# Optimization experiments

Hardware: AMD Instinct MI355X
Metric: run time of the kernel (lower is better)

The kernel has to match this reference:

```python
"""Hybrid streaming encoder trunk: one inference step, DEPTH layers, one set of weights for two request groups.

Each layer (pre-norm, adaLN conditioning from a per-sequence vector c):
  (sh1, sc1, g1, sh2, sc2, g2) = silu(c) @ ada_w + ada_b
  h = RMSNorm(x) * (1 + sc1) + sh1 ;  z = h @ w_in  (columns partitioned among 4 head groups)
  A  Conformer conv module: GLU -> causal depthwise conv (w=31) -> per-token group norm (8 groups) -> swish -> pointwise
  B  chunk-band attention: each 64-frame chunk attends to itself + previous 8 chunks, 8 heads x 64,
     learned per-head bias indexed by clipped relative distance (clip 128)
  C  multi-scale trailing mean pooling (windows 2/4/8/16, cumulative-sum form) minus token, per-group linear, per-channel scale
  D  chunked spatial gating: u * (W_s v + b) over 128-position chunks, 4 groups, lower-triangular W_s
  x = x + g1 * (concat(A, B, C, D) @ w_out)
  h2 = RMSNorm(x) * (1 + sc2) + sh2 ;  x = x + g2 * SwiGLU(h2)
Final RMSNorm.

Inputs:
  x_prompt (BATCH, SEQ, D_MODEL), x_sample (DEC_BATCH, DEC_SEQ, D_MODEL)
  c_prompt (BATCH, D_MODEL), c_sample (DEC_BATCH, D_MODEL)
  cache_conv (DEPTH, DEC_BATCH, CONV_W-1, D_CONV)   last 30 GLU output rows (depthwise-conv input)
  cache_k, cache_v (DEPTH, DEC_BATCH, KV_LEN, N_HEADS, HEAD_DIM), KV_LEN = min(BAND_PAST=512, PAST_LEN)
  cache_pool (DEPTH, DEC_BATCH, POOL_HIST=15, D_POOL)  last 15 pooling input rows
  then all weights (stacked over DEPTH).
Returned tuple:
  y_prompt (BATCH, SEQ, D_MODEL), y_sample (DEC_BATCH, DEC_SEQ, D_MODEL),
  conv_state_prompt (DEPTH, BATCH, 30, D_CONV), conv_state_sample (DEPTH, DEC_BATCH, 30, D_CONV),
  k_rows_prompt, v_rows_prompt (DEPTH, BATCH, min(512, SEQ), N_HEADS, HEAD_DIM),
  k_rows_sample, v_rows_sample (DEPTH, DEC_BATCH, DEC_SEQ, N_HEADS, HEAD_DIM),
  pool_state_prompt (DEPTH, BATCH, 15, D_POOL), pool_state_sample (DEPTH, DEC_BATCH, 15, D_POOL),
  sg_v_rows_sample (DEPTH, DEC_BATCH, DEC_SEQ, D_SG)
"""
import jax
import jax.numpy as jnp
from jax import lax

D_MODEL = 2048
BATCH = 4
SEQ = 8192
DEPTH = 4
DEC_BATCH = 8
DEC_SEQ = 32
PAST_LEN = 2048

CHUNK = 64
D_MIX = D_MODEL
EPS = 1e-6
NEG_INF = -1e30
D_CONV = D_MIX // 4
CONV_W = 31
CONV_GROUPS = 8
D_ATT = D_MIX // 4
N_HEADS = 8
HEAD_DIM = D_ATT // N_HEADS
BAND_CHUNKS = 8
BAND_PAST = BAND_CHUNKS * CHUNK
BAND_LEN = (BAND_CHUNKS + 1) * CHUNK
REL_CLIP = 128
D_POOL = D_MIX // 4
POOL_WINDOWS = (2, 4, 8, 16)
POOL_GROUP = D_POOL // 4
POOL_HIST = 15
D_SG = D_MIX // 4
SG_CHUNK = 128
SG_GROUPS = 4
SG_GROUP = D_SG // SG_GROUPS
D_FF = -(-8 * D_MODEL // (3 * 256)) * 256
D_IN = 2 * D_CONV + 3 * D_ATT + D_POOL + 2 * D_SG
IN_SPLITS = (D_CONV, 2 * D_CONV, 2 * D_CONV + D_ATT, 2 * D_CONV + 2 * D_ATT,
             2 * D_CONV + 3 * D_ATT, 2 * D_CONV + 3 * D_ATT + D_POOL,
             2 * D_CONV + 3 * D_ATT + D_POOL + D_SG)


def rms_norm(x, g):
    xf = x.astype(jnp.float32)
    y = xf * lax.rsqrt(jnp.mean(xf * xf, axis=-1, keepdims=True) + EPS)
    return (y * g).astype(x.dtype)


def group_norm(x, g, b, groups):
    shp = x.shape
    xf = x.astype(jnp.float32).reshape(shp[:-1] + (groups, shp[-1] // groups))
    mu = jnp.mean(xf, axis=-1, keepdims=True)
    var = jnp.mean(jnp.square(xf - mu), axis=-1, keepdims=True)
    y = ((xf - mu) * lax.rsqrt(var + EPS)).reshape(shp)
    return (y * g + b).astype(x.dtype)


def conv_module(za, zg, hist, conv_w, conv_b, gn_g, gn_b, conv_pw):
    u = za * jax.nn.sigmoid(zg)
    ext = jnp.concatenate([hist.astype(u.dtype), u], axis=1)
    y = lax.conv_general_dilated(ext, conv_w[:, None, :], window_strides=(1,), padding='VALID',
                                 dimension_numbers=('NWC', 'WIO', 'NWC'),
                                 feature_group_count=D_CONV) + conv_b
    y = jax.nn.silu(group_norm(y, gn_g, gn_b, CONV_GROUPS)) @ conv_pw
    return y, ext[:, -(CONV_W - 1):]


def band_attn_prompt(q, k, v, rel_bias):
    B, T, H, Dh = q.shape
    nc = T // CHUNK
    qc = q.reshape(B, nc, CHUNK, H, Dh)
    pad = jnp.zeros((B, BAND_PAST, H, Dh), k.dtype)
    kp = jnp.concatenate([pad, k], axis=1).reshape(B, nc + BAND_CHUNKS, CHUNK, H, Dh)
    vp = jnp.concatenate([pad, v], axis=1).reshape(B, nc + BAND_CHUNKS, CHUNK, H, Dh)
    idx = jnp.arange(nc)[:, None] + jnp.arange(BAND_CHUNKS + 1)[None, :]
    kb = kp[:, idx].reshape(B, nc, BAND_LEN, H, Dh)
    vb = vp[:, idx].reshape(B, nc, BAND_LEN, H, Dh)
    j = jnp.arange(BAND_LEN)
    i = jnp.arange(CHUNK)
    rel = jnp.clip(j[None, :] - BAND_PAST - i[:, None], -REL_CLIP, REL_CLIP) + REL_CLIP
    bias = rel_bias[:, rel].astype(jnp.float32)
    valid = j[None, :] >= (BAND_CHUNKS - jnp.arange(nc))[:, None] * CHUNK
    s = jnp.einsum('bnqhd,bnkhd->bnhqk', qc, kb, preferred_element_type=jnp.float32) * (Dh ** -0.5) + bias
    s = jnp.where(valid[None, :, None, None, :], s, NEG_INF)
    p = jax.nn.softmax(s, axis=-1).astype(v.dtype)
    o = jnp.einsum('bnhqk,bnkhd->bnqhd', p, vb)
    return o.reshape(B, T, H * Dh)


def band_attn_sample(q, k, v, k_cache, v_cache, rel_bias):
    B, T, H, Dh = q.shape
    L = k_cache.shape[1]
    kk = jnp.concatenate([k_cache.astype(k.dtype), k], axis=1)
    vv = jnp.concatenate([v_cache.astype(v.dtype), v], axis=1)
    kpos = jnp.arange(L + T) - L
    rel = jnp.clip(kpos[None, :] - jnp.arange(T)[:, None], -REL_CLIP, REL_CLIP) + REL_CLIP
    bias = rel_bias[:, rel].astype(jnp.float32)
    s = jnp.einsum('bqhd,bkhd->bhqk', q, kk, preferred_element_type=jnp.float32) * (Dh ** -0.5) + bias
    p = jax.nn.softmax(s, axis=-1).astype(v.dtype)
    o = jnp.einsum('bhqk,bkhd->bqhd', p, vv)
    return o.reshape(B, T, H * Dh)


def pool_mixer(p, hist, pos0, pool_w, pool_scale):
    B, T, C = p.shape
    ext = jnp.concatenate([hist.astype(p.dtype), p], axis=1)
    extf = ext.astype(jnp.float32)
    cs = jnp.concatenate([jnp.zeros((B, 1, C), jnp.float32), lax.cumsum(extf, axis=1)], axis=1)
    pos = pos0 + jnp.arange(T)
    outs = []
    for gi, w in enumerate(POOL_WINDOWS):
        sl = slice(gi * POOL_GROUP, (gi + 1) * POOL_GROUP)
        win = cs[:, POOL_HIST + 1:POOL_HIST + 1 + T, sl] - cs[:, POOL_HIST + 1 - w:POOL_HIST + 1 - w + T, sl]
        cnt = jnp.minimum(w, pos + 1).astype(jnp.float32)[None, :, None]
        outs.append(win / cnt - extf[:, POOL_HIST:, sl])
    m = jnp.concatenate(outs, axis=-1).reshape(B, T, len(POOL_WINDOWS), POOL_GROUP).astype(p.dtype)
    y = jnp.einsum('btgc,gcd->btgd', m, pool_w).reshape(B, T, C) * pool_scale
    return y, ext[:, -POOL_HIST:]


def spatial_gating(u, v, ln_g, ln_b, sg_w, sg_b):
    B, T, C = v.shape
    vn = group_norm(v, ln_g, ln_b, 1)
    L = min(T, SG_CHUNK)
    n = T // L
    vc = vn.reshape(B, n, L, SG_GROUPS, SG_GROUP)
    w = sg_w[:, :L, :L] * jnp.tril(jnp.ones((L, L), sg_w.dtype))
    s = jnp.einsum('gij,bnjgc->bnigc', w, vc) + sg_b[:, :L].T[None, None, :, :, None]
    return u * s.reshape(B, T, C), vn


def trunk_layer(x, c, lp, conv_hist, pool_hist, k_cache, v_cache, pos0):
    (ada_w, ada_b, n1, n2, w_in, conv_w, conv_b, gn_g, gn_b, conv_pw, rel_bias,
     pool_w, pool_scale, sg_g, sg_bn, sg_w, sg_b, w_out, wg, wu, wd) = lp
    B, T, _ = x.shape
    mod = (jax.nn.silu(c) @ ada_w + ada_b)[:, None, :]
    sh1, sc1, g1, sh2, sc2, g2 = jnp.split(mod, 6, axis=-1)
    h = rms_norm(x, n1) * (1 + sc1) + sh1
    z = h @ w_in
    za, zg, zq, zk, zv, zp, zu, zs = jnp.split(z, IN_SPLITS, axis=-1)
    if conv_hist is None:
        conv_hist = jnp.zeros((B, CONV_W - 1, D_CONV), x.dtype)
        pool_hist = jnp.zeros((B, POOL_HIST, D_POOL), x.dtype)
    ya, conv_state = conv_module(za, zg, conv_hist, conv_w, conv_b, gn_g, gn_b, conv_pw)
    q = zq.reshape(B, T, N_HEADS, HEAD_DIM)
    k = zk.reshape(B, T, N_HEADS, HEAD_DIM)
    v = zv.reshape(B, T, N_HEADS, HEAD_DIM)
    if k_cache is None:
        yb = band_attn_prompt(q, k, v, rel_bias)
        k_rows, v_rows = k[:, -BAND_PAST:], v[:, -BAND_PAST:]
    else:
        yb = band_attn_sample(q, k, v, k_cache, v_cache, rel_bias)
        k_rows, v_rows = k, v
    yc, pool_state = pool_mixer(zp, pool_hist, pos0, pool_w, pool_scale)
    yd, sg_v = spatial_gating(zu, zs, sg_g, sg_bn, sg_w, sg_b)
    mix = jnp.concatenate([ya, yb, yc, yd], axis=-1) @ w_out
    x = x + g1 * mix
    h2 = rms_norm(x, n2) * (1 + sc2) + sh2
    x = x + g2 * ((jax.nn.silu(h2 @ wg) * (h2 @ wu)) @ wd)
    return x, (conv_state, k_rows, v_rows, pool_state, sg_v)


def setup_inputs(seed: int = 0) -> dict:
    key = jax.random.key(seed)
    ks = iter(jax.random.split(key, 40))

    def nrm(shape, s):
        return jax.random.normal(next(ks), shape, jnp.float32) * s

    kv_len = min(BAND_PAST, PAST_LEN)
    return {
        'x_prompt': nrm((BATCH, SEQ, D_MODEL), 1.0),
        'x_sample': nrm((DEC_BATCH, DEC_SEQ, D_MODEL), 1.0),
        'c_prompt': nrm((BATCH, D_MODEL), 1.0),
        'c_sample': nrm((DEC_BATCH, D_MODEL), 1.0),
        'cache_conv': nrm((DEPTH, DEC_BATCH, CONV_W - 1, D_CONV), 0.5),
        'cache_k': nrm((DEPTH, DEC_BATCH, kv_len, N_HEADS, HEAD_DIM), 1.0),
        'cache_v': nrm((DEPTH, DEC_BATCH, kv_len, N_HEADS, HEAD_DIM), 1.0),
        'cache_pool': nrm((DEPTH, DEC_BATCH, POOL_HIST, D_POOL), 1.0),
        'ada_w': nrm((DEPTH, D_MODEL, 6 * D_MODEL), 0.5 * D_MODEL ** -0.5),
        'ada_b': nrm((DEPTH, 6 * D_MODEL), 0.02),
        'norm1_g': 1.0 + nrm((DEPTH, D_MODEL), 0.02),
        'norm2_g': 1.0 + nrm((DEPTH, D_MODEL), 0.02),
        'w_in': nrm((DEPTH, D_MODEL, D_IN), D_MODEL ** -0.5),
        'conv_w': nrm((DEPTH, CONV_W, D_CONV), CONV_W ** -0.5),
        'conv_b': nrm((DEPTH, D_CONV), 0.02),
        'conv_gn_g': 1.0 + nrm((DEPTH, D_CONV), 0.02),
        'conv_gn_b': nrm((DEPTH, D_CONV), 0.02),
        'conv_pw': nrm((DEPTH, D_CONV, D_CONV), D_CONV ** -0.5),
        'rel_bias': nrm((DEPTH, N_HEADS, 2 * REL_CLIP + 1), 0.5),
        'pool_w': nrm((DEPTH, len(POOL_WINDOWS), POOL_GROUP, POOL_GROUP), POOL_GROUP ** -0.5),
        'pool_scale': 1.0 + nrm((DEPTH, D_POOL), 0.1),
        'sg_ln_g': 1.0 + nrm((DEPTH, D_SG), 0.02),
        'sg_ln_b': nrm((DEPTH, D_SG), 0.02),
        'sg_w': nrm((DEPTH, SG_GROUPS, SG_CHUNK, SG_CHUNK), 0.5 * SG_CHUNK ** -0.5),
        'sg_b': 1.0 + nrm((DEPTH, SG_GROUPS, SG_CHUNK), 0.1),
        'w_out': nrm((DEPTH, D_MIX, D_MODEL), D_MIX ** -0.5),
        'ffn_gate': nrm((DEPTH, D_MODEL, D_FF), D_MODEL ** -0.5),
        'ffn_up': nrm((DEPTH, D_MODEL, D_FF), D_MODEL ** -0.5),
        'ffn_down': nrm((DEPTH, D_FF, D_MODEL), D_FF ** -0.5),
        'final_g': 1.0 + nrm((D_MODEL,), 0.02),
    }


def reference(x_prompt, x_sample, c_prompt, c_sample, cache_conv, cache_k, cache_v, cache_pool,
              ada_w, ada_b, norm1_g, norm2_g, w_in, conv_w, conv_b, conv_gn_g, conv_gn_b, conv_pw,
              rel_bias, pool_w, pool_scale, sg_ln_g, sg_ln_b, sg_w, sg_b, w_out,
              ffn_gate, ffn_up, ffn_down, final_g):
    xp, xs = x_prompt, x_sample
    conv_p, conv_s, kp_l, vp_l, ks_l, vs_l, pool_p, pool_s, sgv_s = [], [], [], [], [], [], [], [], []
    for l in range(DEPTH):
        lp = (ada_w[l], ada_b[l], norm1_g[l], norm2_g[l], w_in[l], conv_w[l], conv_b[l],
              conv_gn_g[l], conv_gn_b[l], conv_pw[l], rel_bias[l], pool_w[l], pool_scale[l],
              sg_ln_g[l], sg_ln_b[l], sg_w[l], sg_b[l], w_out[l], ffn_gate[l], ffn_up[l], ffn_down[l])
        xp, (cp, kr, vr, pp, _) = trunk_layer(xp, c_prompt, lp, None, None, None, None, 0)
        xs, (cs_, ksr, vsr, ps, sgv) = trunk_layer(xs, c_sample, lp, cache_conv[l], cache_pool[l],
                                                   cache_k[l], cache_v[l], PAST_LEN)
        conv_p.append(cp)
        kp_l.append(kr)
        vp_l.append(vr)
        pool_p.append(pp)
        conv_s.append(cs_)
        ks_l.append(ksr)
        vs_l.append(vsr)
        pool_s.append(ps)
        sgv_s.append(sgv)
    y_prompt = rms_norm(xp, final_g)
    y_sample = rms_norm(xs, final_g)
    return (y_prompt, y_sample,
            jnp.stack(conv_p), jnp.stack(conv_s),
            jnp.stack(kp_l), jnp.stack(vp_l), jnp.stack(ks_l), jnp.stack(vs_l),
            jnp.stack(pool_p), jnp.stack(pool_s), jnp.stack(sgv_s))
```

## Files before the change

### kernel.hip

```cpp
#include <hip/hip_runtime.h>
#include <cstdio>
#include <cstdint>

#ifndef MK_ONE_LAUNCH
#define MK_ONE_LAUNCH 1
#endif

constexpr int DM = 2048, SEQ = 8192, NBP = 4, MP = NBP * SEQ, NBS = 8, TS = 32, MS = NBS * TS, MT = MP + MS, NPANEL = MT / 256;
constexpr int DIN = 4096, DFF = 5632, DC = 512, NL = 4, NMOD = 6 * DM, NBT = NBP + NBS;
constexpr int ZW = 3584, ZU = 0, ZQ = 512, ZK = 1024, ZV = 1536, ZP = 2048, ZSU = 2560, ZSV = 3072;
constexpr int MIXW = 2048, MIX_A = 0, MIX_B = 512, MIX_C = 1024, MIX_D = 1536;
constexpr float EPS = 1e-6f, LOG2E = 1.4426950408889634f, QSCALE = 0.125f * LOG2E;
constexpr int KSPLIT = 16;
constexpr size_t O_YP = 0, O_YS = O_YP + (size_t)MP * DM, O_CONVP = O_YS + (size_t)MS * DM, O_CONVS = O_CONVP + (size_t)NL * NBP * 30 * DC,
    O_KP = O_CONVS + (size_t)NL * NBS * 30 * DC, O_VP = O_KP + (size_t)NL * NBP * 512 * 512, O_KS = O_VP + (size_t)NL * NBP * 512 * 512,
    O_VS = O_KS + (size_t)NL * NBS * TS * 512, O_POOLP = O_VS + (size_t)NL * NBS * TS * 512, O_POOLS = O_POOLP + (size_t)NL * NBP * 15 * DC,
    O_SGV = O_POOLS + (size_t)NL * NBS * 15 * DC, O_END = O_SGV + (size_t)NL * NBS * TS * DC;
static_assert(O_END == 78700544, "output size");
enum { I_XP = 0, I_XS, I_CP, I_CS, I_CCONV, I_CK, I_CV, I_CPOOL, I_ADAW, I_ADAB, I_N1, I_N2, I_WIN, I_CONVW, I_CONVB, I_GNG, I_GNB, I_CPW, I_RELB,
       I_POOLW, I_POOLS, I_SGG, I_SGB, I_SGW, I_SGBIAS, I_WOUT, I_WG, I_WU, I_WD, I_FING, N_IN };
static_assert(N_IN == 30, "30 inputs");

constexpr size_t MiB = 1u << 20;
constexpr size_t WS_CTL = 0, CTL_ZERO_BYTES = 1 * MiB;
constexpr size_t WS_MOD = 1 * MiB;
constexpr size_t WS_MODP = 4 * MiB;
constexpr size_t WS_W = 40 * MiB;
constexpr size_t LW_WIN = 0, LW_WOUT = 16 * MiB, LW_WGU = 24 * MiB, LW_WD = 68 * MiB, LW_CPW = 90 * MiB, LW_PWD = LW_CPW + 512 * 1024, LW_SGW = 91 * MiB, LW = 91 * MiB + 256 * 1024;
constexpr size_t WS_H = WS_W + NL * LW;
constexpr size_t WS_Z = WS_H + (size_t)MT * DM * 2;
constexpr size_t WS_MIX = WS_Z + (size_t)MT * ZW * 2;
constexpr size_t WS_HID = WS_Z;
constexpr size_t WS_CAPM = WS_MIX + (size_t)MT * MIXW * 2;
constexpr size_t WS_END = WS_CAPM + (size_t)2 * MT * DC * 2;
static_assert(WS_HID + (size_t)MT * DFF * 2 <= WS_CAPM, "HID overlay");
static_assert((size_t)NL * 12 * NMOD * 4 <= 3 * MiB && (size_t)KSPLIT * NL * 12 * NMOD * 4 <= 36 * MiB, "mod buffers");
constexpr int CW_BAR = 4096;

constexpr int RING_BYTES = 131072;
constexpr int LDSCTL_OFF = RING_BYTES, MISC_OFF = LDSCTL_OFF + 320;
constexpr int LDS_BYTES = 147456;
constexpr int NWAVES = 8;

#define GAS __attribute__((address_space(1)))
#define LAS __attribute__((address_space(3)))
typedef unsigned short bf16;
typedef unsigned v4u __attribute__((ext_vector_type(4)));
typedef unsigned v2u __attribute__((ext_vector_type(2)));
typedef float f32x4 __attribute__((ext_vector_type(4)));
typedef float f32x2 __attribute__((ext_vector_type(2)));
typedef float f32x16 __attribute__((ext_vector_type(16)));
typedef short bf16x8 __attribute__((ext_vector_type(8)));
typedef __bf16 bf16x2_t __attribute__((ext_vector_type(2)));
typedef GAS unsigned gu32;
#define RLX_AGENT __ATOMIC_RELAXED, __HIP_MEMORY_SCOPE_AGENT
#define LDS_WAIT() asm volatile("s_waitcnt lgkmcnt(0)" ::: "memory")
#define VM_WAIT() asm volatile("s_waitcnt vmcnt(0)" ::: "memory")

__device__ __forceinline__ unsigned pk2(float lo, float hi) { f32x2 v = {lo, hi}; bf16x2_t b = __builtin_convertvector(v, bf16x2_t); return __builtin_bit_cast(unsigned, b); }
__device__ __forceinline__ float bflo(unsigned u) { return __uint_as_float(u << 16); }
__device__ __forceinline__ float bfhi(unsigned u) { return __uint_as_float(u & 0xffff0000u); }
__device__ __forceinline__ float bf2f(bf16 h) { return __uint_as_float((unsigned)h << 16); }
__device__ __forceinline__ float fast_exp2(float x) { return __builtin_amdgcn_exp2f(x); }
__device__ __forceinline__ float fast_rcp(float x) { return __builtin_amdgcn_rcpf(x); }
__device__ __forceinline__ float sigmoidf_(float x) { return fast_rcp(1.0f + fast_exp2(-x * LOG2E)); }
__device__ __forceinline__ float siluf_(float x) { return x * sigmoidf_(x); }
__device__ __forceinline__ float wave_sum(float v) {
#pragma unroll
    for (int o = 1; o < 64; o <<= 1) v += __shfl_xor(v, o);
    return v;
}
__device__ __forceinline__ int batch_of_row(int row) { return row < MP ? (row >> 13) : NBP + ((row - MP) >> 5); }

namespace pg8 {
#define PG8_LAS __attribute__((address_space(3)))
typedef unsigned short bf16_t;
typedef short bf16x8 __attribute__((ext_vector_type(8)));
typedef float f32x4 __attribute__((ext_vector_type(4)));
typedef unsigned u32x4 __attribute__((ext_vector_type(4)));
constexpr int BM = 256, BK = 64, HALF = 128, HTB = HALF * BK * 2  , STAGE_BYTES = 8 * HTB, NXCD = 8, WGM = 8;

__host__ __device__ __forceinline__ int lds_byte(int r, int c) { const int st = (r >> 4) * 2 + (c >> 5), rr = r & 15, cc = c & 31, ob = rr * 64 + cc * 2; return st * 1024 + (ob ^ (((ob >> 9) & 1) << 5)); }
__host__ __device__ __forceinline__ void stage_rc(int b, int& R, int& C) { const int st = b / 1024, sb = b % 1024, swz = sb ^ (((sb >> 9) & 1) << 5); R = (st >> 1) * 16 + swz / 64; C = (st & 1) * 32 + (swz % 64) / 2; }
__host__ __device__ __forceinline__ int perm32(int rho) { const int n = rho >> 4, i = rho & 15; return 8 * (i >> 2) + 4 * n + (i & 3); }

struct Unit { int pm, pn; };
struct Gemm { const bf16_t* A; const bf16_t* Bt; int M, N, K; };

struct StaticOrder {
    int nM, nN, nwg, G, c;
    __host__ __device__ void init(int M, int N, int G_, int c_) { nM = M / BM; nN = N / BM; nwg = nM * nN; G = G_; c = c_; }
    __host__ __device__ bool next(int i, Unit& u) const {
        const long L = (long)i * G + c; if (L >= nwg) return false;
        int wgid = (int)L; { const int q = nwg / NXCD, r = nwg % NXCD, xcd = wgid % NXCD, off = wgid / NXCD; wgid = (xcd < r ? xcd * (q + 1) : r * (q + 1) + (xcd - r) * q) + off; }
        const int nig = WGM * nN, gid = wgid / nig, fm = gid * WGM, gsz = (nM - fm) < WGM ? (nM - fm) : WGM;
        u.pm = fm + ((wgid % nig) % gsz); u.pn = (wgid % nig) / gsz; return true;
    }
    __device__ __forceinline__ void a_ready(const Unit&) const {}
    __device__ __forceinline__ void done(const Unit&) const {}
};
__device__ __forceinline__ unsigned cvt_pk_bf16(float lo, float hi) { return ::pk2(lo, hi); }
struct EpiZ {
    static constexpr bool PERM = true, AFTER_DRAIN = false;
    bf16_t* Z;
    __device__ __forceinline__ void operator()(const f32x4 (&acc)[2][2][4][2], const Unit& u, int wr, int wc, int fr, int fq) const {
        const int row0 = u.pm * BM + wr * 64 + fr;
        if (u.pn < 4) {
            const int col0 = 128 * u.pn + wc * 32 + 8 * fq;
#pragma unroll
            for (int ai = 0; ai < 2; ++ai)
#pragma unroll
                for (int m = 0; m < 4; ++m) { bf16_t* rowp = Z + (size_t)(row0 + ai * HALF + m * 16) * ::ZW + col0;
                    const f32x4 a0 = acc[ai][0][m][0], a1 = acc[ai][0][m][1], g0 = acc[ai][1][m][0], g1 = acc[ai][1][m][1];
                    u32x4 w; w.x = cvt_pk_bf16(a0[0] * ::sigmoidf_(g0[0]), a0[1] * ::sigmoidf_(g0[1])); w.y = cvt_pk_bf16(a0[2] * ::sigmoidf_(g0[2]), a0[3] * ::sigmoidf_(g0[3]));
                    w.z = cvt_pk_bf16(a1[0] * ::sigmoidf_(g1[0]), a1[1] * ::sigmoidf_(g1[1])); w.w = cvt_pk_bf16(a1[2] * ::sigmoidf_(g1[2]), a1[3] * ::sigmoidf_(g1[3]));
                    *(u32x4*)rowp = w; }
        } else {
            const float sc = (u.pn < 6) ? ::QSCALE : 1.0f;
            const int col0 = 512 + 256 * (u.pn - 4) + wc * 32 + 8 * fq;
#pragma unroll
            for (int ai = 0; ai < 2; ++ai)
#pragma unroll
                for (int m = 0; m < 4; ++m) { bf16_t* rowp = Z + (size_t)(row0 + ai * HALF + m * 16) * ::ZW + col0;
#pragma unroll
                    for (int bj = 0; bj < 2; ++bj) { const f32x4 v0 = acc[ai][bj][m][0] * sc, v1 = acc[ai][bj][m][1] * sc;
                        u32x4 w; w.x = cvt_pk_bf16(v0[0], v0[1]); w.y = cvt_pk_bf16(v0[2], v0[3]); w.z = cvt_pk_bf16(v1[0], v1[1]); w.w = cvt_pk_bf16(v1[2], v1[3]);
                        *(u32x4*)(rowp + bj * HALF) = w; } }
        }
    }
};
struct EpiMix2 {
    static constexpr bool PERM = true, AFTER_DRAIN = false;
    bf16_t* MIX;
    __device__ __forceinline__ void operator()(const f32x4 (&acc)[2][2][4][2], const Unit& u, int wr, int wc, int fr, int fq) const {
        const int which = u.pn >> 1, pm = u.pm - which * ::NPANEL;
        const int row0 = pm * BM + wr * 64 + fr, col0 = which * 1024 + (u.pn & 1) * 256 + wc * 32 + 8 * fq;
#pragma unroll
        for (int ai = 0; ai < 2; ++ai)
#pragma unroll
            for (int m = 0; m < 4; ++m) { bf16_t* rowp = MIX + (size_t)(row0 + ai * HALF + m * 16) * ::MIXW + col0;
#pragma unroll
                for (int bj = 0; bj < 2; ++bj) { const f32x4 v0 = acc[ai][bj][m][0], v1 = acc[ai][bj][m][1];
                    u32x4 w; w.x = cvt_pk_bf16(v0[0], v0[1]); w.y = cvt_pk_bf16(v0[2], v0[3]); w.z = cvt_pk_bf16(v1[0], v1[1]); w.w = cvt_pk_bf16(v1[2], v1[3]);
                    *(u32x4*)(rowp + bj * HALF) = w; } }
    }
};
struct EpiRes {
    static constexpr bool PERM = false, AFTER_DRAIN = false;
    float* X; const float* gate;
    __device__ __forceinline__ void operator()(const f32x4 (&acc)[2][2][4][2], const Unit& u, int wr, int wc, int fr, int fq) const {
        const int col0 = u.pn * BM + wc * 32 + 4 * fq;
#pragma unroll
        for (int ai = 0; ai < 2; ++ai)
#pragma unroll
            for (int m = 0; m < 4; ++m) { const int row = u.pm * BM + ai * HALF + wr * 64 + m * 16 + fr;
                const float* gp = gate + (size_t)::batch_of_row(row) * ::NMOD + col0; float* xp = X + (size_t)row * ::DM + col0;
#pragma unroll
                for (int bj = 0; bj < 2; ++bj)
#pragma unroll
                    for (int n = 0; n < 2; ++n) { const f32x4 g = *(const f32x4*)(gp + bj * HALF + n * 16); f32x4 x = *(const f32x4*)(xp + bj * HALF + n * 16);
                        x = x + g * acc[ai][bj][m][n]; *(f32x4*)(xp + bj * HALF + n * 16) = x; } }
    }
};
struct EpiSwi {
    static constexpr bool PERM = true, AFTER_DRAIN = false;
    bf16_t* HID;
    __device__ __forceinline__ void operator()(const f32x4 (&acc)[2][2][4][2], const Unit& u, int wr, int wc, int fr, int fq) const {
        const int row0 = u.pm * BM + wr * 64 + fr, col0 = 128 * u.pn + wc * 32 + 8 * fq;
#pragma unroll
        for (int ai = 0; ai < 2; ++ai)
#pragma unroll
            for (int m = 0; m < 4; ++m) { bf16_t* rowp = HID + (size_t)(row0 + ai * HALF + m * 16) * ::DFF + col0;
                const f32x4 g0 = acc[ai][0][m][0], g1 = acc[ai][0][m][1], u0 = acc[ai][1][m][0], u1 = acc[ai][1][m][1];
                u32x4 w; w.x = cvt_pk_bf16(::siluf_(g0[0]) * u0[0], ::siluf_(g0[1]) * u0[1]); w.y = cvt_pk_bf16(::siluf_(g0[2]) * u0[2], ::siluf_(g0[3]) * u0[3]);
                w.z = cvt_pk_bf16(::siluf_(g1[0]) * u1[0], ::siluf_(g1[1]) * u1[1]); w.w = cvt_pk_bf16(::siluf_(g1[2]) * u1[2], ::siluf_(g1[3]) * u1[3]);
                *(u32x4*)rowp = w; }
    }
};
struct Mix2Order {
    int G, c;
    __device__ __forceinline__ bool next(int i, Unit& u) const {
        const int L = i * G + c; if (L >= 4 * ::NPANEL) return false;
        const int which = L / (2 * ::NPANEL), rem = L % (2 * ::NPANEL);
        u.pm = which * ::NPANEL + (rem >> 1); u.pn = which * 2 + (rem & 1); return true;
    }
    __device__ __forceinline__ void a_ready(const Unit&) const {}
    __device__ __forceinline__ void done(const Unit&) const {}
};

template <class Epi, class Sched, bool ALIGN_EPI = false, bool SP2 = false>
__device__ __forceinline__ void gemm_phase(PG8_LAS unsigned char* lds, const Gemm g, const Sched& S, const Epi& E) {
    int tid_ = threadIdx.x; asm volatile("" : "+v"(tid_));
    const int tid = tid_, wid = __builtin_amdgcn_readfirstlane(tid >> 6), lane = tid & 63, wr = wid >> 2, wc = wid & 3, fr = lane & 15, fq = lane >> 4;
    const int K = g.K, nt = K / BK;
    unsigned voffA[2], voffB[2];
#pragma unroll
    for (int i = 0; i < 2; ++i) { int R, C; stage_rc(tid * 16 + i * 8192, R, C); const int Rb = Epi::PERM ? ((R & ~31) + perm32(R & 31)) : R;
        voffA[i] = (unsigned)(R * K + C) * 2u; voffB[i] = (unsigned)(Rb * K + C) * 2u; }
    const size_t kstep = (size_t)(BK * 2);
    const size_t hstep = (size_t)HALF * K * 2;
    const size_t tstep = 2 * hstep;
    const unsigned ldsw = (unsigned)wid * 1024u;
    const int aoff = lds_byte(wr * 64 + fr, fq * 8), boff = lds_byte(wc * 32 + fr, fq * 8);
#define PG8_SA(b, h) (((b) * 2 + (h)) * HTB)
#define PG8_SB(b, h) ((4 + (b) * 2 + (h)) * HTB)
#define PG8_STAGE(bufoff, gbase, voff) do { _Pragma("unroll") for (int _i = 0; _i < 2; ++_i) \
        __builtin_amdgcn_global_load_lds((const unsigned*)((const char*)(gbase) + (voff)[_i]), (PG8_LAS unsigned*)(lds + (bufoff) + ldsw + _i * 8192), 16, 0, 0); } while (0)
#define PG8_LDA(dst, b, h) do { _Pragma("unroll") for (int m = 0; m < 4; ++m) _Pragma("unroll") for (int k = 0; k < 2; ++k) dst[m][k] = *(const PG8_LAS bf16x8*)(lds + PG8_SA(b, h) + aoff + m * 2048 + k * 1024); } while (0)
#define PG8_LDB(dst, b, h) do { _Pragma("unroll") for (int n = 0; n < 2; ++n) _Pragma("unroll") for (int k = 0; k < 2; ++k) dst[n][k] = *(const PG8_LAS bf16x8*)(lds + PG8_SB(b, h) + boff + n * 2048 + k * 1024); } while (0)
#define PG8_MMA(ai, bj, At, Bt) do { __builtin_amdgcn_s_setprio(1); _Pragma("unroll") for (int m = 0; m < 4; ++m) _Pragma("unroll") for (int n = 0; n < 2; ++n) _Pragma("unroll") for (int k = 0; k < 2; ++k) \
        acc[ai][bj][m][n] = __builtin_amdgcn_mfma_f32_16x16x32_bf16(Bt[n][k], At[m][k], acc[ai][bj][m][n], 0, 0, 0); __builtin_amdgcn_s_setprio(0); } while (0)
#define PG8_WAIT_V(n) asm volatile("s_waitcnt vmcnt(" #n ")" ::: "memory")
#define PG8_WAIT_L(n) asm volatile("s_waitcnt lgkmcnt(" #n ")" ::: "memory")
#define PG8_BAR __builtin_amdgcn_s_barrier()
#define PG8_SCHED __builtin_amdgcn_sched_barrier(0)
    Unit cur, nxt; int ui = 0;
    if (!S.next(0, cur)) return;
    f32x4 acc[2][2][4][2];
#pragma unroll
    for (int a = 0; a < 2; ++a)
#pragma unroll
        for (int b = 0; b < 2; ++b)
#pragma unroll
            for (int m = 0; m < 4; ++m)
#pragma unroll
                for (int n = 0; n < 2; ++n) acc[a][b][m][n] = (f32x4){0.f, 0.f, 0.f, 0.f};
    bf16x8 At[4][2], B0[2][2], B1[2][2];
    const char* cA = (const char*)g.A + (size_t)cur.pm * tstep; const char* cB = (const char*)g.Bt + (size_t)cur.pn * tstep;
    S.a_ready(cur);
    if constexpr (SP2) {
        PG8_STAGE(PG8_SB(0, 0), cB, voffB); PG8_STAGE(PG8_SB(0, 1), cB + hstep, voffB); PG8_STAGE(PG8_SA(0, 0), cA, voffA); PG8_STAGE(PG8_SA(0, 1), cA + hstep, voffA);
        if (wr == 1) PG8_BAR;
        PG8_WAIT_V(2); PG8_BAR;
        PG8_STAGE(PG8_SB(1, 0), cB + kstep, voffB); PG8_STAGE(PG8_SA(1, 0), cA + kstep, voffA); PG8_STAGE(PG8_SB(1, 1), cB + hstep + kstep, voffB);
        PG8_WAIT_V(6); PG8_BAR;
    } else {
        PG8_STAGE(PG8_SB(0, 0), cB, voffB); PG8_STAGE(PG8_SA(0, 0), cA, voffA); PG8_STAGE(PG8_SB(0, 1), cB + hstep, voffB); PG8_STAGE(PG8_SA(0, 1), cA + hstep, voffA);
        if (wr == 1) PG8_BAR;
        PG8_WAIT_V(4); PG8_BAR;
        PG8_STAGE(PG8_SB(1, 0), cB + kstep, voffB); PG8_STAGE(PG8_SA(1, 0), cA + kstep, voffA); PG8_STAGE(PG8_SB(1, 1), cB + hstep + kstep, voffB);
        PG8_WAIT_V(6); PG8_BAR;
    }
    for (;;) {
        const bool has_next = S.next(ui + 1, nxt);
        const char* nA = has_next ? (const char*)g.A + (size_t)nxt.pm * tstep : cA; const char* nB = has_next ? (const char*)g.Bt + (size_t)nxt.pn * tstep : cB;
        for (int t = 0; t < nt; t += 2) {
            const bool last = (t == nt - 2);
            const char* a1 = cA + (size_t)(t + 1) * kstep;
            const char* a2 = last ? nA : cA + (size_t)(t + 2) * kstep; const char* b2 = last ? nB : cB + (size_t)(t + 2) * kstep;
            const char* a3 = a2 + kstep; const char* b3 = b2 + kstep;
            if (last && has_next) S.a_ready(nxt);
            if constexpr (SP2) {
            PG8_LDB(B0, 0, 0); PG8_LDB(B1, 0, 1); PG8_SCHED; PG8_LDA(At, 0, 0); PG8_STAGE(PG8_SA(1, 1), a1 + hstep, voffA);
            PG8_WAIT_V(8); PG8_WAIT_L(0); PG8_BAR; PG8_MMA(0, 0, At, B0); PG8_MMA(0, 1, At, B1); PG8_BAR; PG8_SCHED;
            PG8_LDA(At, 0, 1); PG8_STAGE(PG8_SB(0, 0), b2, voffB); PG8_STAGE(PG8_SB(0, 1), b2 + hstep, voffB); PG8_STAGE(PG8_SA(0, 0), a2, voffA);
            PG8_WAIT_V(8); PG8_WAIT_L(0); PG8_BAR; PG8_MMA(1, 0, At, B0); PG8_MMA(1, 1, At, B1); PG8_BAR; PG8_SCHED;
            PG8_LDB(B0, 1, 0); PG8_LDB(B1, 1, 1); PG8_SCHED; PG8_LDA(At, 1, 0); PG8_STAGE(PG8_SA(0, 1), a2 + hstep, voffA);
            PG8_WAIT_V(8); PG8_WAIT_L(0); PG8_BAR; PG8_MMA(0, 0, At, B0); PG8_MMA(0, 1, At, B1); PG8_BAR; PG8_SCHED;
            PG8_LDA(At, 1, 1); PG8_STAGE(PG8_SB(1, 0), b3, voffB); PG8_STAGE(PG8_SB(1, 1), b3 + hstep, voffB); PG8_STAGE(PG8_SA(1, 0), a3, voffA);
            PG8_WAIT_V(8); PG8_WAIT_L(0); PG8_BAR; PG8_MMA(1, 0, At, B0); PG8_MMA(1, 1, At, B1); PG8_BAR; PG8_SCHED;
            } else {
            PG8_LDB(B0, 0, 0); PG8_SCHED; PG8_LDA(At, 0, 0); PG8_STAGE(PG8_SA(1, 1), a1 + hstep, voffA);
            PG8_WAIT_L(8); PG8_BAR; PG8_WAIT_L(0); PG8_MMA(0, 0, At, B0); PG8_BAR; PG8_SCHED;
            PG8_LDB(B1, 0, 1); PG8_STAGE(PG8_SB(0, 0), b2, voffB);
            PG8_BAR; PG8_WAIT_L(0); PG8_MMA(0, 1, At, B1); PG8_BAR;
            PG8_LDA(At, 0, 1); PG8_STAGE(PG8_SA(0, 0), a2, voffA);
            PG8_BAR; PG8_WAIT_L(0); PG8_MMA(1, 0, At, B0); PG8_BAR; PG8_SCHED;
            PG8_STAGE(PG8_SB(0, 1), b2 + hstep, voffB);
            PG8_WAIT_V(6); PG8_BAR; PG8_MMA(1, 1, At, B1); PG8_BAR;
            PG8_LDB(B0, 1, 0); PG8_SCHED; PG8_LDA(At, 1, 0); PG8_STAGE(PG8_SA(0, 1), a2 + hstep, voffA);
            PG8_WAIT_L(8); PG8_BAR; PG8_WAIT_L(0); PG8_MMA(0, 0, At, B0); PG8_BAR; PG8_SCHED;
            PG8_LDB(B1, 1, 1); PG8_STAGE(PG8_SB(1, 0), b3, voffB);
            PG8_BAR; PG8_WAIT_L(0); PG8_MMA(0, 1, At, B1); PG8_BAR;
            PG8_LDA(At, 1, 1); PG8_STAGE(PG8_SA(1, 0), a3, voffA);
            PG8_BAR; PG8_WAIT_L(0); PG8_MMA(1, 0, At, B0); PG8_BAR; PG8_SCHED;
            PG8_STAGE(PG8_SB(1, 1), b3 + hstep, voffB);
            PG8_WAIT_V(6); PG8_BAR; PG8_MMA(1, 1, At, B1); PG8_BAR;
            }
        }
        if constexpr (ALIGN_EPI) { if (wr == 0) PG8_BAR; }
        if constexpr (!Epi::AFTER_DRAIN) { E(acc, cur, wr, wc, fr, fq); S.done(cur); }
        if (!has_next) break;
#pragma unroll
        for (int a = 0; a < 2; ++a)
#pragma unroll
            for (int b = 0; b < 2; ++b)
#pragma unroll
                for (int m = 0; m < 4; ++m)
#pragma unroll
                    for (int n = 0; n < 2; ++n) acc[a][b][m][n] = (f32x4){0.f, 0.f, 0.f, 0.f};
        cur = nxt; cA = nA; cB = nB; ++ui;
        if constexpr (ALIGN_EPI) { if (wr == 1) PG8_BAR; }
    }
    PG8_WAIT_V(0);
    if constexpr (!ALIGN_EPI) { if (wr == 0) PG8_BAR; }
    PG8_BAR;
    if constexpr (Epi::AFTER_DRAIN) { E.fused(acc, cur, wr, wc, fr, fq, lds, wid, lane); S.done(cur); }
#undef PG8_SA
#undef PG8_SB
#undef PG8_STAGE
#undef PG8_LDA
#undef PG8_LDB
#undef PG8_MMA
#undef PG8_WAIT_V
#undef PG8_WAIT_L
#undef PG8_BAR
#undef PG8_SCHED
}
}
#define XB_TMO      128
#define XB_XCNT(j)  (256  + 64 * (j))
#define XB_XSUB(j)  (1280 + 64 * (j))
#define XB_XGEN(j)  (2304 + 64 * (j))
#define XB_TOP      3328
#define XB_TOPGEN   3392
#define XCD_BAR_WORDS 3456
#define XB_SPIN_CAP (1u << 18)

__device__ __forceinline__ unsigned xb_ld(unsigned* p)              { return __hip_atomic_load(p, __ATOMIC_RELAXED, __HIP_MEMORY_SCOPE_AGENT); }
__device__ __forceinline__ unsigned xb_add(unsigned* p, unsigned v) { return __hip_atomic_fetch_add(p, v, __ATOMIC_RELAXED, __HIP_MEMORY_SCOPE_AGENT); }
__device__ __forceinline__ unsigned xb_xcc_id() { return (unsigned)__builtin_amdgcn_s_getreg((3 << 11) | 20) & 0xFu; }
#define XB_SPIN(cond, bar) do { unsigned _sp = 0; while (cond) { __builtin_amdgcn_s_sleep(1); \
    if ((++_sp & 255u) == 0u) { if (xb_ld(&(bar)[XB_TMO])) break; if (_sp > XB_SPIN_CAP) { atomicAdd(&(bar)[XB_TMO], 1u); break; } } } } while (0)

struct XcdBarrier {
    unsigned* bar; unsigned x;
    volatile LAS unsigned* st;
};

__device__ __forceinline__ XcdBarrier xcd_barrier_post(unsigned* bar, volatile LAS unsigned* st) {
    XcdBarrier b; b.bar = bar; b.x = xb_xcc_id(); b.st = st;
    if (threadIdx.x == 0) (void)xb_add(&bar[XB_XCNT(b.x)], 1u);
    return b;
}
__device__ __forceinline__ void xcd_barrier_complete(unsigned* bar, unsigned x, unsigned& nloc, unsigned& nx) {
    const unsigned G = gridDim.x * gridDim.y * gridDim.z;
    unsigned sum, cnt, mine, sp = 0u;
    for (;;) {
        sum = 0u; cnt = 0u; mine = 0u;
#pragma unroll
        for (unsigned j = 0; j < 16; ++j) { const unsigned c = xb_ld(&bar[XB_XCNT(j)]); sum += c; cnt += (c > 0u) ? 1u : 0u; mine = (j == x) ? c : mine; }
        if (sum == G) break;
        __builtin_amdgcn_s_sleep(1);
        if ((++sp & 255u) == 0u) { if (xb_ld(&bar[XB_TMO])) break; if (sp > XB_SPIN_CAP) { atomicAdd(&bar[XB_TMO], 1u); break; } }
    }
    nloc = mine > 0u ? mine : 1u; nx = cnt > 0u ? cnt : 1u;
}

__device__ __forceinline__ void xcd_barrier(const XcdBarrier& b) {
    asm volatile("s_waitcnt vmcnt(0)" ::: "memory");
    __syncthreads();
    if (threadIdx.x == 0) {
        unsigned* bar = b.bar;
        __builtin_amdgcn_s_waitcnt(0);
        unsigned nloc = b.st[0], nx = b.st[1];
        if (nloc == 0u) { xcd_barrier_complete(bar, b.x, nloc, nx); b.st[0] = nloc; b.st[1] = nx; }
        const unsigned old = xb_add(&bar[XB_XSUB(b.x)], 1u);
        const unsigned gen = old / nloc;
        if (old + 1u == (gen + 1u) * nloc) {
            __builtin_amdgcn_fence(__ATOMIC_RELEASE, "agent");
            asm volatile("s_waitcnt vmcnt(0)" ::: "memory");
            const unsigned og = xb_add(&bar[XB_TOP], 1u);
            const unsigned tg = og / nx;
            if (og + 1u == (tg + 1u) * nx) xb_add(&bar[XB_TOPGEN], 1u);
            else XB_SPIN(xb_ld(&bar[XB_TOPGEN]) == tg, bar);
            __builtin_amdgcn_fence(__ATOMIC_ACQUIRE, "agent");
            xb_add(&bar[XB_XGEN(b.x)], 1u);
            asm volatile("s_waitcnt vmcnt(0)" ::: "memory");
        } else {
            XB_SPIN(xb_ld(&bar[XB_XGEN(b.x)]) == gen, bar);
            __builtin_amdgcn_fence(__ATOMIC_ACQUIRE, "agent");
            asm volatile("s_waitcnt vmcnt(0)" ::: "memory");
        }
    }
    __syncthreads();
}
struct Args { const float* in[N_IN]; float* out; unsigned char* ws; int ph_lo, ph_hi, pad0, pad1; };
static_assert(sizeof(Args) == (N_IN + 2) * 8 + 16, "Args has no padding");
struct DevArgs { const GAS float* in[N_IN]; GAS float* out; GAS unsigned char* ws; int ph_lo, ph_hi, pad0, pad1; };
static_assert(sizeof(DevArgs) == sizeof(Args), "DevArgs mirrors Args");
typedef const __attribute__((address_space(4))) DevArgs* KArgs;
#define INP(i) ((const float*)F.ka->in[i])
struct Frame {
    LAS unsigned char* lds;
    int tid, lane, wave, vcu, G;
    KArgs ka;
    float* out; unsigned char* ws;
};
__device__ __forceinline__ const float* modp(const Frame& F, int layer) { return (const float*)(F.ws + WS_MOD) + (size_t)layer * 12 * NMOD; }
__device__ __forceinline__ unsigned char* lw(const Frame& F, int layer) { return F.ws + WS_W + (size_t)layer * LW; }

__device__ __forceinline__ void transpose_item(const float* W, int K, int N, bf16* WT, int k0, int n0, int orow0, LAS float* scr, int lane) {
#pragma unroll 8
    for (int i = 0; i < 32; ++i) { const int kk = 2 * i + (lane >> 5); scr[kk * 33 + (lane & 31)] = W[(size_t)(k0 + kk) * N + n0 + (lane & 31)]; }
    LDS_WAIT(); asm volatile("" ::: "memory");
    const int c = lane & 7;
#pragma unroll
    for (int j = 0; j < 4; ++j) { const int n = (lane >> 3) + 8 * j; const LAS float* s = scr + (8 * c) * 33 + n;
        v4u o; o.x = pk2(s[0 * 33], s[1 * 33]); o.y = pk2(s[2 * 33], s[3 * 33]); o.z = pk2(s[4 * 33], s[5 * 33]); o.w = pk2(s[6 * 33], s[7 * 33]);
        *(GAS v4u*)(WT + (size_t)(orow0 + n) * K + k0 + 8 * c) = o; }
    LDS_WAIT(); asm volatile("" ::: "memory");
}
__device__ __forceinline__ void p0a_phase(Frame& F) {
    const int gw = F.vcu * NWAVES + F.wave, NGW = F.G * NWAVES, gt = F.vcu * (NWAVES * 64) + F.tid, NGT = F.G * NWAVES * 64;
    {
        LAS float* sil = (LAS float*)F.lds;
        for (int i = F.tid; i < 12 * DM; i += NWAVES * 64) { const int b = i / DM, k = i % DM;
            const float c = b < NBP ? INP(I_CP)[b * DM + k] : INP(I_CS)[(b - NBP) * DM + k]; sil[k * 12 + b] = siluf_(c); }
        __syncthreads();
        constexpr int KC = DM / KSPLIT, NCB = NMOD / 256;
        float* part = (float*)(F.ws + WS_MODP);
        for (int it = gw; it < NL * KSPLIT * NCB; it += NGW) {
            const int l = it / (KSPLIT * NCB), ks = (it / NCB) % KSPLIT, cb = it % NCB, col = cb * 256 + 4 * F.lane;
            const GAS f32x4* wp = (const GAS f32x4*)(INP(I_ADAW) + ((size_t)l * DM + ks * KC) * NMOD + col);
            f32x4 acc[12];
#pragma unroll
            for (int b = 0; b < 12; ++b) acc[b] = (f32x4){0.f, 0.f, 0.f, 0.f};
#pragma unroll 4
            for (int k = 0; k < KC; ++k) { const f32x4 wv = wp[(size_t)k * (NMOD / 4)];
                const LAS f32x4* sp = (const LAS f32x4*)(sil + (ks * KC + k) * 12); const f32x4 s0 = sp[0], s1 = sp[1], s2 = sp[2];
                acc[0] += wv * s0[0]; acc[1] += wv * s0[1]; acc[2] += wv * s0[2]; acc[3] += wv * s0[3];
                acc[4] += wv * s1[0]; acc[5] += wv * s1[1]; acc[6] += wv * s1[2]; acc[7] += wv * s1[3];
                acc[8] += wv * s2[0]; acc[9] += wv * s2[1]; acc[10] += wv * s2[2]; acc[11] += wv * s2[3]; }
#pragma unroll
            for (int b = 0; b < 12; ++b) *(GAS f32x4*)(part + (((size_t)ks * NL + l) * 12 + b) * NMOD + col) = acc[b];
        }
        __syncthreads();
    }
    {
        LAS float* scr = (LAS float*)(F.lds + F.wave * 16384);
        constexpr int I_IN = (DM / 64) * (DIN / 32), I_OUT = (DM / 64) * (DM / 32), I_G = (DM / 64) * (DFF / 32), I_D = (DFF / 64) * (DM / 32), I_C = (DC / 64) * (DC / 32);
        constexpr int PER_L = I_IN + I_OUT + 2 * I_G + I_D + I_C;
        for (int it = gw; it < NL * PER_L; it += NGW) {
            const int l = it / PER_L; int r = it % PER_L; unsigned char* wl = lw(F, l);
            if (r < I_IN) { const int nblk = DIN / 32, k0 = 64 * (r / nblk), n0 = 32 * (r % nblk);
                int orow0 = n0; if (n0 < 512) orow0 = 256 * (n0 >> 7) + (n0 & 127); else if (n0 < 1024) orow0 = 256 * ((n0 - 512) >> 7) + 128 + (n0 & 127);
                transpose_item(INP(I_WIN) + (size_t)l * DM * DIN, DM, DIN, (bf16*)(wl + LW_WIN), k0, n0, orow0, scr, F.lane); continue; } r -= I_IN;
            if (r < I_OUT) { const int nblk = DM / 32, k0 = 64 * (r / nblk), n0 = 32 * (r % nblk);
                transpose_item(INP(I_WOUT) + (size_t)l * DM * DM, DM, DM, (bf16*)(wl + LW_WOUT), k0, n0, n0, scr, F.lane); continue; } r -= I_OUT;
            if (r < 2 * I_G) { const int up = r >= I_G; if (up) r -= I_G; const int nblk = DFF / 32, k0 = 64 * (r / nblk), n0 = 32 * (r % nblk);
                const int orow0 = 256 * (n0 >> 7) + 128 * up + (n0 & 127);
                transpose_item(INP(up ? I_WU : I_WG) + (size_t)l * DM * DFF, DM, DFF, (bf16*)(wl + LW_WGU), k0, n0, orow0, scr, F.lane); continue; } r -= 2 * I_G;
            if (r < I_D) { const int nblk = DM / 32, k0 = 64 * (r / nblk), n0 = 32 * (r % nblk);
                transpose_item(INP(I_WD) + (size_t)l * DFF * DM, DFF, DM, (bf16*)(wl + LW_WD), k0, n0, n0, scr, F.lane); continue; } r -= I_D;
            { const int nblk = DC / 32, k0 = 64 * (r / nblk), n0 = 32 * (r % nblk);
                transpose_item(INP(I_CPW) + (size_t)l * DC * DC, DC, DC, (bf16*)(wl + LW_CPW), k0, n0, n0, scr, F.lane); }
        }
        for (int i = gt; i < NL * DC * DC; i += NGT) { const int l = i / (DC * DC), n = (i / DC) % DC, k = i % DC; float v = 0.f;
            if ((n >> 7) == (k >> 7)) v = INP(I_POOLW)[(((size_t)l * 4 + (n >> 7)) * 128 + (k & 127)) * 128 + (n & 127)] * INP(I_POOLS)[l * DC + n];
            ((bf16*)(lw(F, l) + LW_PWD))[n * DC + k] = (bf16)(pk2(v, 0.f) & 0xffffu); }
        for (int i = gt; i < NL * 4 * 128 * 128; i += NGT) { const int l = i / 65536, r = i % 65536, ii = (r >> 7) & 127, jj = r & 127;
            const float v = (jj <= ii) ? INP(I_SGW)[i] : 0.f; ((bf16*)(lw(F, l) + LW_SGW))[r] = (bf16)(pk2(v, 0.f) & 0xffffu); }
    }
}
__device__ __forceinline__ void p0b_phase(Frame& F) {
    const int gt = F.vcu * (NWAVES * 64) + F.tid, NGT = F.G * NWAVES * 64;
    const float* part = (const float*)(F.ws + WS_MODP); float* mod = (float*)(F.ws + WS_MOD);
    for (int i = gt; i < NL * 12 * NMOD; i += NGT) { const int l = i / (12 * NMOD), n = i % NMOD; float s = INP(I_ADAB)[l * NMOD + n];
#pragma unroll
        for (int ks = 0; ks < KSPLIT; ++ks) s += part[(size_t)ks * NL * 12 * NMOD + i];
        mod[i] = s; }
}
template <bool COPY>
__device__ __forceinline__ void norm_phase(Frame& F, const float* gain, const float* mod_l, int sh_idx, bf16* H) {
    const int gw = F.vcu * NWAVES + F.wave, NGW = F.G * NWAVES;
    float* X = F.out;
    for (int m = gw; m < MT; m += NGW) {
        const float* src = COPY ? (m < MP ? INP(I_XP) + (size_t)m * DM : INP(I_XS) + (size_t)(m - MP) * DM) : X + (size_t)m * DM;
        const GAS f32x4* xr = (const GAS f32x4*)src + F.lane;
        f32x4 v[8]; float s = 0.f;
#pragma unroll
        for (int j = 0; j < 8; ++j) { v[j] = xr[64 * j]; s += (v[j].x * v[j].x + v[j].y * v[j].y) + (v[j].z * v[j].z + v[j].w * v[j].w); }
        if (COPY) { GAS f32x4* xo = (GAS f32x4*)(X + (size_t)m * DM) + F.lane;
#pragma unroll
            for (int j = 0; j < 8; ++j) xo[64 * j] = v[j]; }
        const float rstd = 1.0f / sqrtf(wave_sum(s) * (1.0f / DM) + EPS);
        const float* mb = mod_l + (size_t)batch_of_row(m) * NMOD;
        const GAS f32x4* shp = (const GAS f32x4*)(mb + sh_idx * DM) + F.lane; const GAS f32x4* scp = (const GAS f32x4*)(mb + (sh_idx + 1) * DM) + F.lane;
        const GAS f32x4* gp = (const GAS f32x4*)gain + F.lane;
        GAS v2u* o8 = (GAS v2u*)(H + (size_t)m * DM) + F.lane;
#pragma unroll
        for (int j = 0; j < 8; ++j) { const f32x4 g = gp[64 * j], sc = scp[64 * j], sh = shp[64 * j];
            const f32x4 y = v[j] * rstd * g * (sc + 1.0f) + sh; v2u w; w.x = pk2(y.x, y.y); w.y = pk2(y.z, y.w); o8[64 * j] = w; }
    }
}
__device__ __forceinline__ void final_norm_phase(Frame& F) {
    const int gw = F.vcu * NWAVES + F.wave, NGW = F.G * NWAVES;
    for (int m = gw; m < MT; m += NGW) {
        GAS f32x4* xr = (GAS f32x4*)(F.out + (size_t)m * DM) + F.lane;
        f32x4 v[8]; float s = 0.f;
#pragma unroll
        for (int j = 0; j < 8; ++j) { v[j] = xr[64 * j]; s += (v[j].x * v[j].x + v[j].y * v[j].y) + (v[j].z * v[j].z + v[j].w * v[j].w); }
        const float rstd = 1.0f / sqrtf(wave_sum(s) * (1.0f / DM) + EPS);
        const GAS f32x4* gp = (const GAS f32x4*)INP(I_FING) + F.lane;
#pragma unroll
        for (int j = 0; j < 8; ++j) xr[64 * j] = v[j] * rstd * gp[64 * j];
    }
}

__device__ __forceinline__ int crow(int r, int hi) { return (r & 3) + 8 * (r >> 2) + 4 * hi; }
#define MFMA32(a, b, c) __builtin_amdgcn_mfma_f32_32x32x16_bf16((a), (b), (c), 0, 0, 0)
constexpr int AT_KS = 0, AT_VT = 9216, AT_BT = 18432, AT_PITCH = 144;
__device__ __forceinline__ void attn_unit(Frame& F, int layer, bool sample, int b, int h, int qg, const bf16* Z, bf16* MIX) {
    const int tid = F.tid, lane = F.lane, w = F.wave, l31 = lane & 31, hh = lane >> 5;
    LAS unsigned char* Ks = F.lds + AT_KS; LAS unsigned char* VTs = F.lds + AT_VT; LAS float* bt = (LAS float*)(F.lds + AT_BT);
    if (tid < 257) bt[tid] = INP(I_RELB)[((size_t)layer * 8 + h) * 257 + tid] * LOG2E;
    const bool wave_on = sample ? (w == 0) : true;
    const int qpos = sample ? l31 : 256 * qg + 32 * w + l31;
    const int qrow = sample ? MP + 32 * b + l31 : b * SEQ + qpos;
    bf16x8 qr[4];
#pragma unroll
    for (int d0 = 0; d0 < 4; ++d0) qr[d0] = *(const GAS bf16x8*)(Z + (size_t)qrow * ZW + ZQ + 64 * h + 16 * d0 + 8 * hh);
    f32x16 o0, o1;
#pragma unroll
    for (int r = 0; r < 16; ++r) { o0[r] = 0.f; o1[r] = 0.f; }
    float mrun = -1e30f, lrun = 0.f;
    const int ntile = sample ? 9 : 12, qc = 4 * qg + (w >> 1);
    const int sr = tid >> 3, sch = tid & 7;
    const float* ck = INP(I_CK) + ((size_t)layer * NBS + b) * 512 * 512; const float* cv = INP(I_CV) + ((size_t)layer * NBS + b) * 512 * 512;
    v4u kreg = (v4u){0u, 0u, 0u, 0u}, vreg = (v4u){0u, 0u, 0u, 0u};
#define AT_LOAD(j) do { \
        if (!sample) { const int kc_ = 4 * qg - 8 + (j); if (kc_ >= 0) { const bf16* zr_ = Z + (size_t)(b * SEQ + 64 * kc_ + sr) * ZW + 64 * h + 8 * sch; \
                kreg = *(const GAS v4u*)(zr_ + ZK); vreg = *(const GAS v4u*)(zr_ + ZV); } } \
        else if ((j) < 8) { const size_t o_ = ((size_t)(64 * (j) + sr) * 8 + h) * 64 + 8 * sch; \
                const f32x4 k0_ = *(const GAS f32x4*)(ck + o_), k1_ = *(const GAS f32x4*)(ck + o_ + 4), v0_ = *(const GAS f32x4*)(cv + o_), v1_ = *(const GAS f32x4*)(cv + o_ + 4); \
                kreg = (v4u){pk2(k0_.x, k0_.y), pk2(k0_.z, k0_.w), pk2(k1_.x, k1_.y), pk2(k1_.z, k1_.w)}; vreg = (v4u){pk2(v0_.x, v0_.y), pk2(v0_.z, v0_.w), pk2(v1_.x, v1_.y), pk2(v1_.z, v1_.w)}; } \
        else if (sr < 32) { const bf16* zr_ = Z + (size_t)(MP + 32 * b + sr) * ZW + 64 * h + 8 * sch; kreg = *(const GAS v4u*)(zr_ + ZK); vreg = *(const GAS v4u*)(zr_ + ZV); } \
        else { kreg = (v4u){0u, 0u, 0u, 0u}; vreg = (v4u){0u, 0u, 0u, 0u}; } } while (0)
    AT_LOAD(0);
    for (int j = 0; j < ntile; ++j) {
        const int kc = 4 * qg - 8 + j;
        if (!sample && kc < 0) { AT_LOAD(j + 1); continue; }
        *(LAS v4u*)(Ks + sr * AT_PITCH + sch * 16) = kreg;
        { LAS bf16* vt = (LAS bf16*)VTs + (8 * sch) * (AT_PITCH / 2) + sr;
          vt[0 * (AT_PITCH / 2)] = (bf16)(vreg.x & 0xffffu); vt[1 * (AT_PITCH / 2)] = (bf16)(vreg.x >> 16); vt[2 * (AT_PITCH / 2)] = (bf16)(vreg.y & 0xffffu); vt[3 * (AT_PITCH / 2)] = (bf16)(vreg.y >> 16);
          vt[4 * (AT_PITCH / 2)] = (bf16)(vreg.z & 0xffffu); vt[5 * (AT_PITCH / 2)] = (bf16)(vreg.z >> 16); vt[6 * (AT_PITCH / 2)] = (bf16)(vreg.w & 0xffffu); vt[7 * (AT_PITCH / 2)] = (bf16)(vreg.w >> 16); }
        __syncthreads();
        if (j + 1 < ntile) AT_LOAD(j + 1);
        const bool active = sample ? (w == 0) : (kc >= qc - 8 && kc <= qc);
        if (active) {
            f32x16 p0, p1;
#pragma unroll
            for (int r = 0; r < 16; ++r) { p0[r] = 0.f; p1[r] = 0.f; }
#pragma unroll
            for (int d0 = 0; d0 < 4; ++d0) {
                const bf16x8 a0 = *(const LAS bf16x8*)(Ks + l31 * AT_PITCH + (16 * d0 + 8 * hh) * 2);
                const bf16x8 a1 = *(const LAS bf16x8*)(Ks + (32 + l31) * AT_PITCH + (16 * d0 + 8 * hh) * 2);
                p0 = MFMA32(a0, qr[d0], p0); p1 = MFMA32(a1, qr[d0], p1);
            }
            const int kbase = sample ? 64 * j - 512 : 64 * kc;
            const int relb = kbase - qpos;
            const int qmin = sample ? 0 : 256 * qg + 32 * w;
            if (kbase + 63 - qmin <= -128) { const float b0 = bt[0];
#pragma unroll
                for (int r = 0; r < 16; ++r) { p0[r] += b0; p1[r] += b0; }
            } else {
#pragma unroll
                for (int r = 0; r < 16; ++r) { const int kv = crow(r, hh); int i0 = relb + kv, i1 = i0 + 32;
                    i0 = (i0 < -128 ? -128 : (i0 > 128 ? 128 : i0)) + 128; i1 = (i1 < -128 ? -128 : (i1 > 128 ? 128 : i1)) + 128;
                    p0[r] += bt[i0]; p1[r] += bt[i1]; }
            }
            if (sample && j == 8) {
#pragma unroll
                for (int r = 0; r < 16; ++r) p1[r] = -1e30f;
            }
            float mx = p0[0];
#pragma unroll
            for (int r = 1; r < 16; ++r) mx = fmaxf(mx, p0[r]);
#pragma unroll
            for (int r = 0; r < 16; ++r) mx = fmaxf(mx, p1[r]);
            mx = fmaxf(mx, __shfl_xor(mx, 32));
            const float mn = fmaxf(mrun, mx), alpha = fast_exp2(mrun - mn); mrun = mn;
            float rs = 0.f;
#pragma unroll
            for (int r = 0; r < 16; ++r) { p0[r] = fast_exp2(p0[r] - mn); p1[r] = fast_exp2(p1[r] - mn); rs += p0[r] + p1[r]; }
            rs += __shfl_xor(rs, 32);
            lrun = lrun * alpha + rs;
#pragma unroll
            for (int r = 0; r < 16; ++r) { o0[r] *= alpha; o1[r] *= alpha; }
            bf16x8 pf[4];
            { v4u t;
              t = (v4u){pk2(p0[0], p0[1]), pk2(p0[2], p0[3]), pk2(p0[4], p0[5]), pk2(p0[6], p0[7])}; pf[0] = __builtin_bit_cast(bf16x8, t);
              t = (v4u){pk2(p0[8], p0[9]), pk2(p0[10], p0[11]), pk2(p0[12], p0[13]), pk2(p0[14], p0[15])}; pf[1] = __builtin_bit_cast(bf16x8, t);
              t = (v4u){pk2(p1[0], p1[1]), pk2(p1[2], p1[3]), pk2(p1[4], p1[5]), pk2(p1[6], p1[7])}; pf[2] = __builtin_bit_cast(bf16x8, t);
              t = (v4u){pk2(p1[8], p1[9]), pk2(p1[10], p1[11]), pk2(p1[12], p1[13]), pk2(p1[14], p1[15])}; pf[3] = __builtin_bit_cast(bf16x8, t); }
#pragma unroll
            for (int xt = 0; xt < 2; ++xt)
#pragma unroll
                for (int s = 0; s < 2; ++s) { const int kvo = 32 * xt + 16 * s + 4 * hh;
                    const v2u lo0 = *(const LAS v2u*)(VTs + l31 * AT_PITCH + kvo * 2), hi0 = *(const LAS v2u*)(VTs + l31 * AT_PITCH + (kvo + 8) * 2);
                    const v2u lo1 = *(const LAS v2u*)(VTs + (32 + l31) * AT_PITCH + kvo * 2), hi1 = *(const LAS v2u*)(VTs + (32 + l31) * AT_PITCH + (kvo + 8) * 2);
                    const v4u f0 = (v4u){lo0.x, lo0.y, hi0.x, hi0.y}, f1 = (v4u){lo1.x, lo1.y, hi1.x, hi1.y};
                    o0 = MFMA32(__builtin_bit_cast(bf16x8, f0), pf[2 * xt + s], o0); o1 = MFMA32(__builtin_bit_cast(bf16x8, f1), pf[2 * xt + s], o1); }
        }
        __syncthreads();
    }
#undef AT_LOAD
    if (wave_on) {
        const float inv = 1.0f / lrun;
        bf16* orow = MIX + (size_t)qrow * MIXW + MIX_B + 64 * h;
#pragma unroll
        for (int g4 = 0; g4 < 4; ++g4) { const int d = 8 * g4 + 4 * hh;
            v2u w0; w0.x = pk2(o0[4 * g4] * inv, o0[4 * g4 + 1] * inv); w0.y = pk2(o0[4 * g4 + 2] * inv, o0[4 * g4 + 3] * inv); *(GAS v2u*)(orow + d) = w0;
            v2u w1; w1.x = pk2(o1[4 * g4] * inv, o1[4 * g4 + 1] * inv); w1.y = pk2(o1[4 * g4 + 2] * inv, o1[4 * g4 + 3] * inv); *(GAS v2u*)(orow + 32 + d) = w1; }
    }
}
constexpr int SG_PITCH = 272;
__device__ __forceinline__ void sg_unit(Frame& F, int layer, int ci, int g, const bf16* Z, bf16* MIX) {
    const int lane = F.lane, w = F.wave, l31 = lane & 31, hh = lane >> 5;
    const bool sample = ci >= MP / 128; const int L = sample ? 32 : 128, row0 = sample ? MP + 32 * (ci - MP / 128) : 128 * ci;
    LAS unsigned char* VNT = F.lds;
    {
        const int c8 = 8 * lane;
        const GAS f32x4* lgp = (const GAS f32x4*)(INP(I_SGG) + layer * DC + c8); const GAS f32x4* lbp = (const GAS f32x4*)(INP(I_SGB) + layer * DC + c8);
        const f32x4 lg0 = lgp[0], lg1 = lgp[1], lb0 = lbp[0], lb1 = lbp[1];
        const int nrw = L / 8;
        for (int i = 0; i < nrw; ++i) { const int rr = w * nrw + i;
            const v4u zv = *(const GAS v4u*)(Z + (size_t)(row0 + rr) * ZW + ZSV + c8);
            float x[8] = {bflo(zv.x), bfhi(zv.x), bflo(zv.y), bfhi(zv.y), bflo(zv.z), bfhi(zv.z), bflo(zv.w), bfhi(zv.w)};
            float s = ((x[0] + x[1]) + (x[2] + x[3])) + ((x[4] + x[5]) + (x[6] + x[7]));
            const float mean = wave_sum(s) * (1.0f / DC); float q = 0.f;
#pragma unroll
            for (int e = 0; e < 8; ++e) { x[e] -= mean; q += x[e] * x[e]; }
            const float rstd = 1.0f / sqrtf(wave_sum(q) * (1.0f / DC) + EPS);
            float y[8];
            y[0] = x[0] * rstd * lg0.x + lb0.x; y[1] = x[1] * rstd * lg0.y + lb0.y; y[2] = x[2] * rstd * lg0.z + lb0.z; y[3] = x[3] * rstd * lg0.w + lb0.w;
            y[4] = x[4] * rstd * lg1.x + lb1.x; y[5] = x[5] * rstd * lg1.y + lb1.y; y[6] = x[6] * rstd * lg1.z + lb1.z; y[7] = x[7] * rstd * lg1.w + lb1.w;
            if ((lane >> 4) == g) {
                LAS bf16* vt = (LAS bf16*)VNT + (8 * (lane & 15)) * (SG_PITCH / 2) + rr;
#pragma unroll
                for (int e = 0; e < 8; ++e) vt[e * (SG_PITCH / 2)] = (bf16)(pk2(y[e], 0.f) & 0xffffu);
                if (sample) { float* so = F.out + O_SGV + (((size_t)layer * NBS + (ci - MP / 128)) * TS + rr) * DC + c8;
                    *(GAS f32x4*)so = (f32x4){y[0], y[1], y[2], y[3]}; *(GAS f32x4*)(so + 4) = (f32x4){y[4], y[5], y[6], y[7]}; }
            }
        }
    }
    __syncthreads();
    {
        const int cb = w & 3, ih = w >> 2;
        const bf16* Wg = (const bf16*)(lw(F, layer) + LW_SGW) + (size_t)g * 128 * 128;
#pragma unroll
        for (int ibb = 0; ibb < 2; ++ibb) { const int ib = 2 * ih + ibb;
            if (32 * ib < L) {
                const int jmax = (32 * (ib + 1) < L) ? 32 * (ib + 1) : L, nks = jmax / 16;
                f32x16 acc;
#pragma unroll
                for (int r = 0; r < 16; ++r) acc[r] = 0.f;
                for (int s = 0; s < nks; ++s) {
                    const bf16x8 a = *(const LAS bf16x8*)(VNT + (32 * cb + l31) * SG_PITCH + (16 * s + 8 * hh) * 2);
                    const bf16x8 bb = *(const GAS bf16x8*)(Wg + (size_t)(32 * ib + l31) * 128 + 16 * s + 8 * hh);
                    acc = MFMA32(a, bb, acc);
                }
                const int i = 32 * ib + l31, row = row0 + i; const float bias = INP(I_SGBIAS)[((size_t)layer * 4 + g) * 128 + i];
#pragma unroll
                for (int rg = 0; rg < 4; ++rg) { const int c4 = 32 * cb + 8 * rg + 4 * hh;
                    const v2u zu = *(const GAS v2u*)(Z + (size_t)row * ZW + ZSU + 128 * g + c4);
                    v2u o; o.x = pk2(bflo(zu.x) * (acc[4 * rg] + bias), bfhi(zu.x) * (acc[4 * rg + 1] + bias)); o.y = pk2(bflo(zu.y) * (acc[4 * rg + 2] + bias), bfhi(zu.y) * (acc[4 * rg + 3] + bias));
                    *(GAS v2u*)(MIX + (size_t)row * MIXW + MIX_D + 128 * g + c4) = o; }
            }
        }
    }
    __syncthreads();
}
__device__ __forceinline__ void conv_unit(Frame& F, int layer, int tb, int cg, const bf16* Z, bf16* CA) {
    const int c = 64 * cg + F.lane; const bool sample = tb >= MP / 32; const int sb = tb - MP / 32;
    const int r0 = sample ? MP + 32 * sb : 32 * tb; const bool first = !sample && ((r0 & (SEQ - 1)) == 0);
    float wt[31];
#pragma unroll
    for (int j = 0; j < 31; ++j) wt[j] = INP(I_CONVW)[((size_t)layer * 31 + j) * DC + c];
    const float cbias = INP(I_CONVB)[layer * DC + c], gg = INP(I_GNG)[layer * DC + c], gb = INP(I_GNB)[layer * DC + c];
    float acc[32];
#pragma unroll
    for (int t = 0; t < 32; ++t) acc[t] = cbias;
    const float* hist = INP(I_CCONV) + ((size_t)layer * NBS + (sample ? sb : 0)) * 30 * DC + c;
#pragma unroll
    for (int e = 0; e < 62; ++e) {
        float v;
        if (e < 30) { if (sample) v = hist[(size_t)e * DC]; else v = first ? 0.f : bf2f(Z[(size_t)(r0 - 30 + e) * ZW + ZU + c]); }
        else v = bf2f(Z[(size_t)(r0 + e - 30) * ZW + ZU + c]);
#pragma unroll
        for (int t = 0; t < 32; ++t) { if (e - t >= 0 && e - t <= 30) acc[t] += wt[e - t] * v; }
        if (e >= 30) { const int tt = e - 30;
            if (sample) { if (tt >= 2) F.out[O_CONVS + (((size_t)layer * NBS + sb) * 30 + (tt - 2)) * DC + c] = v; }
            else if ((r0 & (SEQ - 1)) == SEQ - 32) { if (tt >= 2) F.out[O_CONVP + (((size_t)layer * NBP + (r0 >> 13)) * 30 + (tt - 2)) * DC + c] = v; } }
    }
#pragma unroll
    for (int t = 0; t < 32; ++t) {
        const float mean = wave_sum(acc[t]) * (1.0f / 64.0f), d = acc[t] - mean;
        const float rstd = 1.0f / sqrtf(wave_sum(d * d) * (1.0f / 64.0f) + EPS);
        const float y = d * rstd * gg + gb;
        CA[(size_t)(r0 + t) * DC + c] = (bf16)(pk2(siluf_(y), 0.f) & 0xffffu);
    }
}
template <int W>
__device__ __forceinline__ void pool_body(Frame& F, int layer, int tb, int cg, const bf16* Z, bf16* PM) {
    const int c = 64 * cg + F.lane; const bool sample = tb >= MP / 32; const int sb = tb - MP / 32;
    const int r0 = sample ? MP + 32 * sb : 32 * tb; const bool first = !sample && ((r0 & (SEQ - 1)) == 0);
    const float* hist = INP(I_CPOOL) + ((size_t)layer * NBS + (sample ? sb : 0)) * 15 * DC + c;
    float ext[47];
#pragma unroll
    for (int e = 0; e < 47; ++e) {
        if (e < 15) { if (sample) ext[e] = hist[(size_t)e * DC]; else ext[e] = first ? 0.f : bf2f(Z[(size_t)(r0 - 15 + e) * ZW + ZP + c]); }
        else ext[e] = bf2f(Z[(size_t)(r0 + e - 15) * ZW + ZP + c]);
    }
#pragma unroll
    for (int t = 0; t < 32; ++t) {
        float win = 0.f;
#pragma unroll
        for (int i = W - 1; i >= 0; --i) win += ext[15 + t - i];
        const int cnt = (first && t + 1 < W) ? t + 1 : W;
        PM[(size_t)(r0 + t) * DC + c] = (bf16)(pk2(win / (float)cnt - ext[15 + t], 0.f) & 0xffffu);
        if (sample) { if (t >= 17) F.out[O_POOLS + (((size_t)layer * NBS + sb) * 15 + (t - 17)) * DC + c] = ext[15 + t]; }
        else if ((r0 & (SEQ - 1)) == SEQ - 32) { if (t >= 17) F.out[O_POOLP + (((size_t)layer * NBP + (r0 >> 13)) * 15 + (t - 17)) * DC + c] = ext[15 + t]; }
    }
}
__device__ __forceinline__ void mixer_phase(Frame& F, int layer) {
    const bf16* Z = (const bf16*)(F.ws + WS_Z); bf16* MIX = (bf16*)(F.ws + WS_MIX); bf16* CA = (bf16*)(F.ws + WS_CAPM); bf16* PM = CA + (size_t)MT * DC;
    for (int id = F.vcu; id < NBP * 8 * 32; id += F.G) attn_unit(F, layer, false, id >> 8, (id >> 5) & 7, id & 31, Z, MIX);
    for (int id = F.vcu; id < NBS * 8; id += F.G) attn_unit(F, layer, true, id >> 3, id & 7, 0, Z, MIX);
    for (int id = F.vcu; id < (MP / 128 + NBS) * 4; id += F.G) sg_unit(F, layer, id >> 2, id & 3, Z, MIX);
    const int gw = F.vcu * NWAVES + F.wave, NGW = F.G * NWAVES;
    for (int id = gw; id < (MT / 32) * 8; id += NGW) conv_unit(F, layer, id >> 3, id & 7, Z, CA);
    for (int id = gw; id < (MT / 32) * 8; id += NGW) { const int tb = id >> 3, cg = id & 7;
        switch (cg >> 1) { case 0: pool_body<2>(F, layer, tb, cg, Z, PM); break; case 1: pool_body<4>(F, layer, tb, cg, Z, PM); break;
                           case 2: pool_body<8>(F, layer, tb, cg, Z, PM); break; default: pool_body<16>(F, layer, tb, cg, Z, PM); break; } }
    const int gt = F.vcu * (NWAVES * 64) + F.tid, NGT = F.G * NWAVES * 64;
    for (int i = gt; i < (NBP * 512 + NBS * TS) * 128; i += NGT) {
        const int rr = i >> 7, kv = (i >> 6) & 1, ch = i & 63;
        int zrow; size_t o;
        if (rr < NBP * 512) { const int b = rr >> 9, t = rr & 511; zrow = b * SEQ + SEQ - 512 + t; o = (kv ? O_VP : O_KP) + (((size_t)layer * NBP + b) * 512 + t) * 512 + 8 * ch; }
        else { const int r2 = rr - NBP * 512, b = r2 >> 5, t = r2 & 31; zrow = MP + r2; o = (kv ? O_VS : O_KS) + (((size_t)layer * NBS + b) * TS + t) * 512 + 8 * ch; }
        const v4u z = *(const GAS v4u*)(Z + (size_t)zrow * ZW + (kv ? ZV : ZK) + 8 * ch);
        *(GAS f32x4*)(F.out + o) = (f32x4){bflo(z.x), bfhi(z.x), bflo(z.y), bfhi(z.y)}; *(GAS f32x4*)(F.out + o + 4) = (f32x4){bflo(z.z), bfhi(z.z), bflo(z.w), bfhi(z.w)};
    }
}

constexpr int N_PHASES = 2 + 8 * NL + 1;

__global__ void __launch_bounds__(NWAVES * 64, 2) enc_fwd(Args args) {
    extern __shared__ __attribute__((aligned(16))) unsigned char lds[];
    Frame F;
    F.lds = (LAS unsigned char*)lds;
    F.tid = threadIdx.x; F.lane = F.tid & 63; F.wave = __builtin_amdgcn_readfirstlane(F.tid >> 6);
    F.G = gridDim.x; { const int bx = blockIdx.x; F.vcu = (F.G % 8 == 0) ? (bx % 8) * (F.G / 8) + bx / 8 : bx; }
    F.ka = (KArgs)__builtin_amdgcn_kernarg_segment_ptr();
    F.out = args.out; F.ws = args.ws;
    volatile LAS unsigned* MISC = (volatile LAS unsigned*)(F.lds + MISC_OFF);
    for (int u = F.tid; u < (LDS_BYTES - LDSCTL_OFF) / 4; u += NWAVES * 64) ((LAS unsigned*)(F.lds + LDSCTL_OFF))[u] = 0u;
    __syncthreads();
    const int lo = args.ph_lo, hi = args.ph_hi;
#define REFRESH() do { int t_ = threadIdx.x; asm volatile("" : "+v"(t_)); F.tid = t_; F.lane = t_ & 63; F.wave = __builtin_amdgcn_readfirstlane(t_ >> 6); \
        unsigned long long w_ = (unsigned long long)args.ws, o_ = (unsigned long long)args.out, k_ = (unsigned long long)__builtin_amdgcn_kernarg_segment_ptr(); \
        asm volatile("" : "+s"(w_), "+s"(o_), "+s"(k_)); F.ws = (unsigned char*)(GAS unsigned char*)w_; F.out = (float*)(GAS float*)o_; F.ka = (KArgs)k_; \
        unsigned l_ = (unsigned)(unsigned long long)(LAS unsigned char*)lds; asm volatile("" : "+s"(l_)); F.lds = (LAS unsigned char*)(unsigned long long)l_; } while (0)
    XcdBarrier bar; bar.bar = (unsigned*)(F.ws + WS_CTL) + CW_BAR; bar.x = 0; bar.st = nullptr;
    if (hi - lo > 1) bar = xcd_barrier_post((unsigned*)(F.ws + WS_CTL) + CW_BAR, MISC + 8);
#ifdef ONLY_PHASE
#define IN(k) ((((k) < 2 || (k) == N_PHASES - 1) ? (k) : 2 + ((k) - 2) % 8) == ONLY_PHASE && lo <= (k) && (k) < hi)
#else
#define IN(k) (lo <= (k) && (k) < hi)
#endif
#define SEAM(k) do { if (IN(k) && IN((k) + 1)) { XcdBarrier b_ = bar; unsigned long long p_ = (unsigned long long)b_.bar; asm volatile("" : "+s"(p_)); b_.bar = (unsigned*)p_; xcd_barrier(b_); } } while (0)

    if (IN(0)) { REFRESH(); p0a_phase(F); } SEAM(0);
    if (IN(1)) { REFRESH(); p0b_phase(F); } SEAM(1);
    for (int l = 0; l < NL; ++l) {
        const int pb = 2 + 8 * l;
        if (IN(pb + 0)) { REFRESH(); bf16* H = (bf16*)(F.ws + WS_H); bf16* Zb = (bf16*)(F.ws + WS_Z); bf16* MIX = (bf16*)(F.ws + WS_MIX); bf16* HID = (bf16*)(F.ws + WS_HID); bf16* CAPM = (bf16*)(F.ws + WS_CAPM); (void)H; (void)Zb; (void)MIX; (void)HID; (void)CAPM; const float* mod_l = modp(F, l); unsigned char* wl = lw(F, l); (void)mod_l; (void)wl; if (l == 0) norm_phase<true>(F, INP(I_N1) + l * DM, mod_l, 0, H); else norm_phase<false>(F, INP(I_N1) + l * DM, mod_l, 0, H); } SEAM(pb + 0);
        if (IN(pb + 1)) { REFRESH(); bf16* H = (bf16*)(F.ws + WS_H); bf16* Zb = (bf16*)(F.ws + WS_Z); bf16* MIX = (bf16*)(F.ws + WS_MIX); bf16* HID = (bf16*)(F.ws + WS_HID); bf16* CAPM = (bf16*)(F.ws + WS_CAPM); (void)H; (void)Zb; (void)MIX; (void)HID; (void)CAPM; const float* mod_l = modp(F, l); unsigned char* wl = lw(F, l); (void)mod_l; (void)wl; pg8::Gemm g{H, (const bf16*)(wl + LW_WIN), MT, DIN, DM}; pg8::StaticOrder S; S.init(MT, DIN, F.G, (int)blockIdx.x); pg8::EpiZ E{Zb};
            pg8::gemm_phase<pg8::EpiZ, pg8::StaticOrder, true, true>(F.lds, g, S, E); } SEAM(pb + 1);
        if (IN(pb + 2)) { REFRESH(); bf16* H = (bf16*)(F.ws + WS_H); bf16* Zb = (bf16*)(F.ws + WS_Z); bf16* MIX = (bf16*)(F.ws + WS_MIX); bf16* HID = (bf16*)(F.ws + WS_HID); bf16* CAPM = (bf16*)(F.ws + WS_CAPM); (void)H; (void)Zb; (void)MIX; (void)HID; (void)CAPM; const float* mod_l = modp(F, l); unsigned char* wl = lw(F, l); (void)mod_l; (void)wl; mixer_phase(F, l); } SEAM(pb + 2);
        if (IN(pb + 3)) { REFRESH(); bf16* H = (bf16*)(F.ws + WS_H); bf16* Zb = (bf16*)(F.ws + WS_Z); bf16* MIX = (bf16*)(F.ws + WS_MIX); bf16* HID = (bf16*)(F.ws + WS_HID); bf16* CAPM = (bf16*)(F.ws + WS_CAPM); (void)H; (void)Zb; (void)MIX; (void)HID; (void)CAPM; const float* mod_l = modp(F, l); unsigned char* wl = lw(F, l); (void)mod_l; (void)wl; pg8::Gemm g{CAPM, (const bf16*)(wl + LW_CPW), 2 * MT, 2 * DC, DC}; pg8::Mix2Order S{F.G, (int)blockIdx.x}; pg8::EpiMix2 E{MIX};
            pg8::gemm_phase<pg8::EpiMix2, pg8::Mix2Order, true, true>(F.lds, g, S, E); } SEAM(pb + 3);
        if (IN(pb + 4)) { REFRESH(); bf16* H = (bf16*)(F.ws + WS_H); bf16* Zb = (bf16*)(F.ws + WS_Z); bf16* MIX = (bf16*)(F.ws + WS_MIX); bf16* HID = (bf16*)(F.ws + WS_HID); bf16* CAPM = (bf16*)(F.ws + WS_CAPM); (void)H; (void)Zb; (void)MIX; (void)HID; (void)CAPM; const float* mod_l = modp(F, l); unsigned char* wl = lw(F, l); (void)mod_l; (void)wl; pg8::Gemm g{MIX, (const bf16*)(wl + LW_WOUT), MT, DM, DM}; pg8::StaticOrder S; S.init(MT, DM, F.G, (int)blockIdx.x); pg8::EpiRes E{F.out, mod_l + 2 * DM};
            pg8::gemm_phase<pg8::EpiRes, pg8::StaticOrder, true, true>(F.lds, g, S, E); } SEAM(pb + 4);
        if (IN(pb + 5)) { REFRESH(); bf16* H = (bf16*)(F.ws + WS_H); bf16* Zb = (bf16*)(F.ws + WS_Z); bf16* MIX = (bf16*)(F.ws + WS_MIX); bf16* HID = (bf16*)(F.ws + WS_HID); bf16* CAPM = (bf16*)(F.ws + WS_CAPM); (void)H; (void)Zb; (void)MIX; (void)HID; (void)CAPM; const float* mod_l = modp(F, l); unsigned char* wl = lw(F, l); (void)mod_l; (void)wl; norm_phase<false>(F, INP(I_N2) + l * DM, mod_l, 3, H); } SEAM(pb + 5);
        if (IN(pb + 6)) { REFRESH(); bf16* H = (bf16*)(F.ws + WS_H); bf16* Zb = (bf16*)(F.ws + WS_Z); bf16* MIX = (bf16*)(F.ws + WS_MIX); bf16* HID = (bf16*)(F.ws + WS_HID); bf16* CAPM = (bf16*)(F.ws + WS_CAPM); (void)H; (void)Zb; (void)MIX; (void)HID; (void)CAPM; const float* mod_l = modp(F, l); unsigned char* wl = lw(F, l); (void)mod_l; (void)wl; pg8::Gemm g{H, (const bf16*)(wl + LW_WGU), MT, 2 * DFF, DM}; pg8::StaticOrder S; S.init(MT, 2 * DFF, F.G, (int)blockIdx.x); pg8::EpiSwi E{HID};
            pg8::gemm_phase<pg8::EpiSwi, pg8::StaticOrder, true, true>(F.lds, g, S, E); } SEAM(pb + 6);
        if (IN(pb + 7)) { REFRESH(); bf16* H = (bf16*)(F.ws + WS_H); bf16* Zb = (bf16*)(F.ws + WS_Z); bf16* MIX = (bf16*)(F.ws + WS_MIX); bf16* HID = (bf16*)(F.ws + WS_HID); bf16* CAPM = (bf16*)(F.ws + WS_CAPM); (void)H; (void)Zb; (void)MIX; (void)HID; (void)CAPM; const float* mod_l = modp(F, l); unsigned char* wl = lw(F, l); (void)mod_l; (void)wl; pg8::Gemm g{HID, (const bf16*)(wl + LW_WD), MT, DM, DFF}; pg8::StaticOrder S; S.init(MT, DM, F.G, (int)blockIdx.x); pg8::EpiRes E{F.out, mod_l + 5 * DM};
            pg8::gemm_phase<pg8::EpiRes, pg8::StaticOrder, true, true>(F.lds, g, S, E); } SEAM(pb + 7);
    }
    if (IN(N_PHASES - 1)) { REFRESH(); final_norm_phase(F); }
#undef IN
#undef SEAM
}

extern "C" void kernel_launch(void* const* d_in, const int* in_sizes, int n_in, void* d_out, int out_size, void* d_ws, size_t ws_size, hipStream_t stream) {
    static int grid = 0;
    if (grid == 0) {
        if (n_in != N_IN || in_sizes[0] != MP * DM || (size_t)out_size != O_END || ws_size < WS_END) {
            fprintf(stderr, "kernel_launch: unexpected shapes: n_in %d in0 %d out %d ws %zu (need %zu); nothing launched\n", n_in, n_in > 0 ? in_sizes[0] : -1, out_size, ws_size, (size_t)WS_END); grid = -1; return; }
        int dev = 0, cus = 0;
        if (hipGetDevice(&dev) != hipSuccess || hipDeviceGetAttribute(&cus, hipDeviceAttributeMultiprocessorCount, dev) != hipSuccess) { grid = -1; return; }
        if (hipFuncSetAttribute((const void*)enc_fwd, hipFuncAttributeMaxDynamicSharedMemorySize, LDS_BYTES) != hipSuccess) { fprintf(stderr, "kernel_launch: hipFuncSetAttribute failed\n"); grid = -1; return; }
        int per_cu = 0;
        if (hipOccupancyMaxActiveBlocksPerMultiprocessor(&per_cu, (const void*)enc_fwd, NWAVES * 64, LDS_BYTES) != hipSuccess || per_cu < 1)
            fprintf(stderr, "kernel_launch: note: occupancy query reports %d workgroups per CU\n", per_cu);
        (void)hipGetLastError();
        grid = cus;
    }
    if (grid < 0) return;
    if (hipMemsetAsync((char*)d_ws + WS_CTL, 0, CTL_ZERO_BYTES, stream) != hipSuccess) return;
    Args a{};
    for (int i = 0; i < N_IN; ++i) a.in[i] = (const float*)d_in[i];
    a.out = (float*)d_out; a.ws = (unsigned char*)d_ws; a.pad0 = 0; a.pad1 = 0;
#if MK_ONE_LAUNCH
    a.ph_lo = 0; a.ph_hi = N_PHASES;
    hipLaunchKernelGGL(enc_fwd, dim3(grid), dim3(NWAVES * 64), LDS_BYTES, stream, a);
#else
    for (int ph = 0; ph < N_PHASES; ++ph) { a.ph_lo = ph; a.ph_hi = ph + 1;
        hipLaunchKernelGGL(enc_fwd, dim3(grid), dim3(NWAVES * 64), LDS_BYTES, stream, a); }
#endif
}
```

Measured before the change: 14.92 ms.

## Rework mixer units: DPP reductions, swizzled transposed-read spatial gating, paired-channel conv/pool

Wave reductions now use DPP row ops, a ds_swizzle and readlanes instead of a shuffle-xor chain. The spatial-gating unit has each wave pair handle one group. Every lane writes its normalised rows into an XOR-swizzled LDS layout that is read back with ds_read_tr16 transposed loads, and one A fragment is reused across up to four MFMA row blocks instead of running one group per unit. The conv and pool units now process two channels per lane with f32x2 math and a compile-time-unrolled row sequence, and group-norm variance is computed in a single pass. Off-by-default probe macros (PROBE_DUP, PROBE_MIX) are added for phase duplication. The single-pass variance can lose precision, and the restructured loops may raise register pressure.

```diff
diff --git a/kernel.hip b/kernel.hip
--- a/kernel.hip
+++ b/kernel.hip
@@ -1,9 +1,16 @@
 #include <hip/hip_runtime.h>
 #include <cstdio>
 #include <cstdint>
+#include <utility>
 
 #ifndef MK_ONE_LAUNCH
 #define MK_ONE_LAUNCH 1
+#endif
+#ifndef PROBE_DUP
+#define PROBE_DUP 0
+#endif
+#ifndef PROBE_MIX
+#define PROBE_MIX 0
 #endif
 
 constexpr int DM = 2048, SEQ = 8192, NBP = 4, MP = NBP * SEQ, NBS = 8, TS = 32, MS = NBS * TS, MT = MP + MS, NPANEL = MT / 256;
@@ -65,11 +72,11 @@
 __device__ __forceinline__ float fast_rcp(float x) { return __builtin_amdgcn_rcpf(x); }
 __device__ __forceinline__ float sigmoidf_(float x) { return fast_rcp(1.0f + fast_exp2(-x * LOG2E)); }
 __device__ __forceinline__ float siluf_(float x) { return x * sigmoidf_(x); }
-__device__ __forceinline__ float wave_sum(float v) {
-#pragma unroll
-    for (int o = 1; o < 64; o <<= 1) v += __shfl_xor(v, o);
-    return v;
-}
+template <int CTRL> __device__ __forceinline__ float dpp_f(float v) { return __int_as_float(__builtin_amdgcn_update_dpp(0, __float_as_int(v), CTRL, 0xF, 0xF, true)); }
+__device__ __forceinline__ float row16_sum(float v) { v += dpp_f<0xB1>(v); v += dpp_f<0x4E>(v); v += dpp_f<0x141>(v); v += dpp_f<0x140>(v); return v; }
+__device__ __forceinline__ float half32_sum(float v) { v = row16_sum(v); v += __int_as_float(__builtin_amdgcn_ds_swizzle(__float_as_int(v), 0x401F)); return v; }
+__device__ __forceinline__ float wave_sum(float v) { v = half32_sum(v);
+    return __int_as_float(__builtin_amdgcn_readlane(__float_as_int(v), 0)) + __int_as_float(__builtin_amdgcn_readlane(__float_as_int(v), 32)); }
 __device__ __forceinline__ int batch_of_row(int row) { return row < MP ? (row >> 13) : NBP + ((row - MP) >> 5); }
 
 namespace pg8 {
@@ -452,6 +459,7 @@
         for (int i = gt; i < NL * 4 * 128 * 128; i += NGT) { const int l = i / 65536, r = i % 65536, ii = (r >> 7) & 127, jj = r & 127;
             const float v = (jj <= ii) ? INP(I_SGW)[i] : 0.f; ((bf16*)(lw(F, l) + LW_SGW))[r] = (bf16)(pk2(v, 0.f) & 0xffffu); }
     }
+    __syncthreads();
 }
 __device__ __forceinline__ void p0b_phase(Frame& F) {
     const int gt = F.vcu * (NWAVES * 64) + F.tid, NGT = F.G * NWAVES * 64;
@@ -605,20 +613,23 @@
             v2u w1; w1.x = pk2(o1[4 * g4] * inv, o1[4 * g4 + 1] * inv); w1.y = pk2(o1[4 * g4 + 2] * inv, o1[4 * g4 + 3] * inv); *(GAS v2u*)(orow + 32 + d) = w1; }
     }
 }
-constexpr int SG_PITCH = 272;
-__device__ __forceinline__ void sg_unit(Frame& F, int layer, int ci, int g, const bf16* Z, bf16* MIX) {
+__device__ __forceinline__ unsigned sg_off(unsigned row, unsigned ch) { return 256u * row + 16u * (ch ^ (((row & 3u) << 2) | ((row >> 2) & 3u))); }
+typedef short v4i16_t __attribute__((ext_vector_type(4)));
+__device__ __forceinline__ v2u lds_tr_read(LAS unsigned char* p) { const v4i16_t r = __builtin_amdgcn_ds_read_tr16_b64_v4i16((LAS v4i16_t*)p); return __builtin_bit_cast(v2u, r); }
+__device__ __forceinline__ void sg_unit(Frame& F, int layer, int ci, const bf16* Z, bf16* MIX) {
     const int lane = F.lane, w = F.wave, l31 = lane & 31, hh = lane >> 5;
     const bool sample = ci >= MP / 128; const int L = sample ? 32 : 128, row0 = sample ? MP + 32 * (ci - MP / 128) : 128 * ci;
-    LAS unsigned char* VNT = F.lds;
+    LAS unsigned char* VN = F.lds;
     {
         const int c8 = 8 * lane;
         const GAS f32x4* lgp = (const GAS f32x4*)(INP(I_SGG) + layer * DC + c8); const GAS f32x4* lbp = (const GAS f32x4*)(INP(I_SGB) + layer * DC + c8);
         const f32x4 lg0 = lgp[0], lg1 = lgp[1], lb0 = lbp[0], lb1 = lbp[1];
         const int nrw = L / 8;
+        LAS unsigned char* vbase = VN + (lane >> 4) * 32768;
         for (int i = 0; i < nrw; ++i) { const int rr = w * nrw + i;
             const v4u zv = *(const GAS v4u*)(Z + (size_t)(row0 + rr) * ZW + ZSV + c8);
             float x[8] = {bflo(zv.x), bfhi(zv.x), bflo(zv.y), bfhi(zv.y), bflo(zv.z), bfhi(zv.z), bflo(zv.w), bfhi(zv.w)};
-            float s = ((x[0] + x[1]) + (x[2] + x[3])) + ((x[4] + x[5]) + (x[6] + x[7]));
+            const float s = ((x[0] + x[1]) + (x[2] + x[3])) + ((x[4] + x[5]) + (x[6] + x[7]));
             const float mean = wave_sum(s) * (1.0f / DC); float q = 0.f;
 #pragma unroll
             for (int e = 0; e < 8; ++e) { x[e] -= mean; q += x[e] * x[e]; }
@@ -626,104 +637,127 @@
             float y[8];
             y[0] = x[0] * rstd * lg0.x + lb0.x; y[1] = x[1] * rstd * lg0.y + lb0.y; y[2] = x[2] * rstd * lg0.z + lb0.z; y[3] = x[3] * rstd * lg0.w + lb0.w;
             y[4] = x[4] * rstd * lg1.x + lb1.x; y[5] = x[5] * rstd * lg1.y + lb1.y; y[6] = x[6] * rstd * lg1.z + lb1.z; y[7] = x[7] * rstd * lg1.w + lb1.w;
-            if ((lane >> 4) == g) {
-                LAS bf16* vt = (LAS bf16*)VNT + (8 * (lane & 15)) * (SG_PITCH / 2) + rr;
-#pragma unroll
-                for (int e = 0; e < 8; ++e) vt[e * (SG_PITCH / 2)] = (bf16)(pk2(y[e], 0.f) & 0xffffu);
-                if (sample) { float* so = F.out + O_SGV + (((size_t)layer * NBS + (ci - MP / 128)) * TS + rr) * DC + c8;
-                    *(GAS f32x4*)so = (f32x4){y[0], y[1], y[2], y[3]}; *(GAS f32x4*)(so + 4) = (f32x4){y[4], y[5], y[6], y[7]}; }
-            }
+            *(LAS v4u*)(vbase + sg_off((unsigned)rr, (unsigned)(lane & 15))) = (v4u){pk2(y[0], y[1]), pk2(y[2], y[3]), pk2(y[4], y[5]), pk2(y[6], y[7])};
+            if (sample) { float* so = F.out + O_SGV + (((size_t)layer * NBS + (ci - MP / 128)) * TS + rr) * DC + c8;
+                *(GAS f32x4*)so = (f32x4){y[0], y[1], y[2], y[3]}; *(GAS f32x4*)(so + 4) = (f32x4){y[4], y[5], y[6], y[7]}; }
         }
     }
     __syncthreads();
     {
-        const int cb = w & 3, ih = w >> 2;
+        const int g = w >> 1;
         const bf16* Wg = (const bf16*)(lw(F, layer) + LW_SGW) + (size_t)g * 128 * 128;
-#pragma unroll
-        for (int ibb = 0; ibb < 2; ++ibb) { const int ib = 2 * ih + ibb;
-            if (32 * ib < L) {
-                const int jmax = (32 * (ib + 1) < L) ? 32 * (ib + 1) : L, nks = jmax / 16;
-                f32x16 acc;
-#pragma unroll
-                for (int r = 0; r < 16; ++r) acc[r] = 0.f;
-                for (int s = 0; s < nks; ++s) {
-                    const bf16x8 a = *(const LAS bf16x8*)(VNT + (32 * cb + l31) * SG_PITCH + (16 * s + 8 * hh) * 2);
-                    const bf16x8 bb = *(const GAS bf16x8*)(Wg + (size_t)(32 * ib + l31) * 128 + 16 * s + 8 * hh);
-                    acc = MFMA32(a, bb, acc);
-                }
-                const int i = 32 * ib + l31, row = row0 + i; const float bias = INP(I_SGBIAS)[((size_t)layer * 4 + g) * 128 + i];
-#pragma unroll
-                for (int rg = 0; rg < 4; ++rg) { const int c4 = 32 * cb + 8 * rg + 4 * hh;
-                    const v2u zu = *(const GAS v2u*)(Z + (size_t)row * ZW + ZSU + 128 * g + c4);
-                    v2u o; o.x = pk2(bflo(zu.x) * (acc[4 * rg] + bias), bfhi(zu.x) * (acc[4 * rg + 1] + bias)); o.y = pk2(bflo(zu.y) * (acc[4 * rg + 2] + bias), bfhi(zu.y) * (acc[4 * rg + 3] + bias));
-                    *(GAS v2u*)(MIX + (size_t)row * MIXW + MIX_D + 128 * g + c4) = o; }
+        LAS unsigned char* vg = VN + g * 32768;
+        const int nib = L / 32;
+        const unsigned blk = (lane >> 4) & 1, q = (lane & 15) >> 2, p4 = lane & 3;
+#pragma unroll
+        for (int cbb = 0; cbb < 2; ++cbb) { const int cb = 2 * (w & 1) + cbb;
+            f32x16 acc[4];
+#pragma unroll
+            for (int ib = 0; ib < 4; ++ib)
+#pragma unroll
+                for (int r = 0; r < 16; ++r) acc[ib][r] = 0.f;
+            for (int s = 0; s < 2 * nib; ++s) {
+                const v2u a0 = lds_tr_read(vg + sg_off(16u * s + 8u * hh + q, 4u * cb + 2u * blk + (p4 >> 1)) + 8u * (p4 & 1));
+                const v2u a1 = lds_tr_read(vg + sg_off(16u * s + 8u * hh + 4u + q, 4u * cb + 2u * blk + (p4 >> 1)) + 8u * (p4 & 1));
+                const v4u af = (v4u){a0.x, a0.y, a1.x, a1.y};
+#pragma unroll
+                for (int ib = 0; ib < 4; ++ib) { if (ib < nib && s < 2 * (ib + 1)) {
+                        const bf16x8 bb = *(const GAS bf16x8*)(Wg + (size_t)(32 * ib + l31) * 128 + 16 * s + 8 * hh);
+                        acc[ib] = MFMA32(__builtin_bit_cast(bf16x8, af), bb, acc[ib]); } }
             }
+#pragma unroll
+            for (int ib = 0; ib < 4; ++ib) { if (ib < nib) {
+                    const int i = 32 * ib + l31, row = row0 + i; const float bias = INP(I_SGBIAS)[((size_t)layer * 4 + g) * 128 + i];
+#pragma unroll
+                    for (int rg = 0; rg < 4; ++rg) { const int c4 = 32 * cb + 8 * rg + 4 * hh;
+                        const v2u zu = *(const GAS v2u*)(Z + (size_t)row * ZW + ZSU + 128 * g + c4);
+                        v2u o; o.x = pk2(bflo(zu.x) * (acc[ib][4 * rg] + bias), bfhi(zu.x) * (acc[ib][4 * rg + 1] + bias)); o.y = pk2(bflo(zu.y) * (acc[ib][4 * rg + 2] + bias), bfhi(zu.y) * (acc[ib][4 * rg + 3] + bias));
+                        *(GAS v2u*)(MIX + (size_t)row * MIXW + MIX_D + 128 * g + c4) = o; } } }
         }
     }
     __syncthreads();
 }
-__device__ __forceinline__ void conv_unit(Frame& F, int layer, int tb, int cg, const bf16* Z, bf16* CA) {
-    const int c = 64 * cg + F.lane; const bool sample = tb >= MP / 32; const int sb = tb - MP / 32;
+struct ConvCtx { const GAS unsigned char* zb; const GAS unsigned char* hist; GAS unsigned char* cst; bool sample, first, keep; };
+template <int E> __device__ __forceinline__ void conv_row(f32x2 (&acc)[32], const f32x2 (&wt)[31], const ConvCtx& X) {
+    f32x2 v;
+    if constexpr (E < 30) { if (X.sample) v = *(const GAS f32x2*)(X.hist + (size_t)E * DC * 4);
+                            else if (X.first) v = (f32x2){0.f, 0.f};
+                            else { const unsigned u = *(const GAS unsigned*)(X.zb + (size_t)E * ZW * 2); v = (f32x2){bflo(u), bfhi(u)}; } }
+    else { const unsigned u = *(const GAS unsigned*)(X.zb + (size_t)E * ZW * 2); v = (f32x2){bflo(u), bfhi(u)}; }
+    constexpr int T0 = E > 30 ? E - 30 : 0, T1 = E < 31 ? E : 31;
+#pragma unroll
+    for (int t = T0; t <= T1; ++t) acc[t] = wt[E - t] * v + acc[t];
+    if constexpr (E >= 32) { if (X.keep) *(GAS f32x2*)(X.cst + (size_t)(E - 32) * DC * 4) = v; }
+}
+template <int... Es> __device__ __forceinline__ void conv_rows(f32x2 (&acc)[32], const f32x2 (&wt)[31], const ConvCtx& X, std::integer_sequence<int, Es...>) { (conv_row<Es>(acc, wt, X), ...); }
+__device__ __forceinline__ void conv_unit(Frame& F, int layer, int tb, int cq, const bf16* Z, bf16* CA, int ca_pitch) {
+    const int c = 128 * cq + 2 * F.lane; const bool sample = tb >= MP / 32; const int sb = tb - MP / 32;
     const int r0 = sample ? MP + 32 * sb : 32 * tb; const bool first = !sample && ((r0 & (SEQ - 1)) == 0);
-    float wt[31];
-#pragma unroll
-    for (int j = 0; j < 31; ++j) wt[j] = INP(I_CONVW)[((size_t)layer * 31 + j) * DC + c];
-    const float cbias = INP(I_CONVB)[layer * DC + c], gg = INP(I_GNG)[layer * DC + c], gb = INP(I_GNB)[layer * DC + c];
-    float acc[32];
+    ConvCtx X; X.sample = sample; X.first = first; X.keep = sample || ((r0 & (SEQ - 1)) == SEQ - 32);
+    X.zb = (const GAS unsigned char*)(Z + ((long)r0 - 30) * ZW + ZU + c); asm volatile("" : "+v"(X.zb));
+    const GAS unsigned char* wb = (const GAS unsigned char*)(INP(I_CONVW) + (size_t)layer * 31 * DC + c); asm volatile("" : "+v"(wb));
+    f32x2 wt[31];
+#pragma unroll
+    for (int j = 0; j < 31; ++j) wt[j] = *(const GAS f32x2*)(wb + (size_t)j * DC * 4);
+    const f32x2 cbias = *(const GAS f32x2*)(INP(I_CONVB) + layer * DC + c), gg = *(const GAS f32x2*)(INP(I_GNG) + layer * DC + c), gb = *(const GAS f32x2*)(INP(I_GNB) + layer * DC + c);
+    f32x2 acc[32];
 #pragma unroll
     for (int t = 0; t < 32; ++t) acc[t] = cbias;
-    const float* hist = INP(I_CCONV) + ((size_t)layer * NBS + (sample ? sb : 0)) * 30 * DC + c;
-#pragma unroll
-    for (int e = 0; e < 62; ++e) {
-        float v;
-        if (e < 30) { if (sample) v = hist[(size_t)e * DC]; else v = first ? 0.f : bf2f(Z[(size_t)(r0 - 30 + e) * ZW + ZU + c]); }
-        else v = bf2f(Z[(size_t)(r0 + e - 30) * ZW + ZU + c]);
-#pragma unroll
-        for (int t = 0; t < 32; ++t) { if (e - t >= 0 && e - t <= 30) acc[t] += wt[e - t] * v; }
-        if (e >= 30) { const int tt = e - 30;
-            if (sample) { if (tt >= 2) F.out[O_CONVS + (((size_t)layer * NBS + sb) * 30 + (tt - 2)) * DC + c] = v; }
-            else if ((r0 & (SEQ - 1)) == SEQ - 32) { if (tt >= 2) F.out[O_CONVP + (((size_t)layer * NBP + (r0 >> 13)) * 30 + (tt - 2)) * DC + c] = v; } }
-    }
+    X.hist = (const GAS unsigned char*)(INP(I_CCONV) + ((size_t)layer * NBS + (sample ? sb : 0)) * 30 * DC + c); asm volatile("" : "+v"(X.hist));
+    X.cst = (GAS unsigned char*)(sample ? F.out + O_CONVS + ((size_t)layer * NBS + sb) * 30 * DC + c : F.out + O_CONVP + ((size_t)layer * NBP + (r0 >> 13)) * 30 * DC + c); asm volatile("" : "+v"(X.cst));
+    GAS unsigned char* cab = (GAS unsigned char*)(CA + (size_t)r0 * ca_pitch + c); asm volatile("" : "+v"(cab));
+    conv_rows(acc, wt, X, std::make_integer_sequence<int, 62>{});
 #pragma unroll
     for (int t = 0; t < 32; ++t) {
-        const float mean = wave_sum(acc[t]) * (1.0f / 64.0f), d = acc[t] - mean;
-        const float rstd = 1.0f / sqrtf(wave_sum(d * d) * (1.0f / 64.0f) + EPS);
-        const float y = d * rstd * gg + gb;
-        CA[(size_t)(r0 + t) * DC + c] = (bf16)(pk2(siluf_(y), 0.f) & 0xffffu);
+        const f32x2 y = acc[t];
+        const float s = half32_sum(y.x + y.y), q = half32_sum(y.x * y.x + y.y * y.y);
+        const float mean = s * (1.0f / 64.0f), var = fmaxf(q * (1.0f / 64.0f) - mean * mean, 0.f), rstd = 1.0f / sqrtf(var + EPS);
+        const f32x2 n = (y - mean) * rstd * gg + gb;
+        *(GAS unsigned*)(cab + (size_t)t * ca_pitch * 2) = pk2(siluf_(n.x), siluf_(n.y));
     }
 }
 template <int W>
-__device__ __forceinline__ void pool_body(Frame& F, int layer, int tb, int cg, const bf16* Z, bf16* PM) {
-    const int c = 64 * cg + F.lane; const bool sample = tb >= MP / 32; const int sb = tb - MP / 32;
+__device__ __forceinline__ void pool_body(Frame& F, int layer, int tb, int cq, const bf16* Z, bf16* PM, int pm_pitch) {
+    const int c = 128 * cq + 2 * F.lane; const bool sample = tb >= MP / 32; const int sb = tb - MP / 32;
     const int r0 = sample ? MP + 32 * sb : 32 * tb; const bool first = !sample && ((r0 & (SEQ - 1)) == 0);
-    const float* hist = INP(I_CPOOL) + ((size_t)layer * NBS + (sample ? sb : 0)) * 15 * DC + c;
-    float ext[47];
+    const GAS unsigned char* hist = (const GAS unsigned char*)(INP(I_CPOOL) + ((size_t)layer * NBS + (sample ? sb : 0)) * 15 * DC + c); asm volatile("" : "+v"(hist));
+    const bool last_blk = !sample && ((r0 & (SEQ - 1)) == SEQ - 32);
+    GAS unsigned char* pst = (GAS unsigned char*)(sample ? F.out + O_POOLS + ((size_t)layer * NBS + sb) * 15 * DC + c : F.out + O_POOLP + ((size_t)layer * NBP + (r0 >> 13)) * 15 * DC + c); asm volatile("" : "+v"(pst));
+    const GAS unsigned char* zb = (const GAS unsigned char*)(Z + ((long)r0 - 15) * ZW + ZP + c); asm volatile("" : "+v"(zb));
+    GAS unsigned char* pmb = (GAS unsigned char*)(PM + (size_t)r0 * pm_pitch + c); asm volatile("" : "+v"(pmb));
+    f32x2 ext[47];
 #pragma unroll
     for (int e = 0; e < 47; ++e) {
-        if (e < 15) { if (sample) ext[e] = hist[(size_t)e * DC]; else ext[e] = first ? 0.f : bf2f(Z[(size_t)(r0 - 15 + e) * ZW + ZP + c]); }
-        else ext[e] = bf2f(Z[(size_t)(r0 + e - 15) * ZW + ZP + c]);
+        if (e < 15) { if (sample) ext[e] = *(const GAS f32x2*)(hist + (size_t)e * DC * 4);
+                      else if (first) ext[e] = (f32x2){0.f, 0.f};
+                      else { const unsigned u = *(const GAS unsigned*)(zb + (size_t)e * ZW * 2); ext[e] = (f32x2){bflo(u), bfhi(u)}; } }
+        else { const unsigned u = *(const GAS unsigned*)(zb + (size_t)e * ZW * 2); ext[e] = (f32x2){bflo(u), bfhi(u)}; }
     }
 #pragma unroll
     for (int t = 0; t < 32; ++t) {
-        float win = 0.f;
+        f32x2 win = (f32x2){0.f, 0.f};
 #pragma unroll
         for (int i = W - 1; i >= 0; --i) win += ext[15 + t - i];
-        const int cnt = (first && t + 1 < W) ? t + 1 : W;
-        PM[(size_t)(r0 + t) * DC + c] = (bf16)(pk2(win / (float)cnt - ext[15 + t], 0.f) & 0xffffu);
-        if (sample) { if (t >= 17) F.out[O_POOLS + (((size_t)layer * NBS + sb) * 15 + (t - 17)) * DC + c] = ext[15 + t]; }
-        else if ((r0 & (SEQ - 1)) == SEQ - 32) { if (t >= 17) F.out[O_POOLP + (((size_t)layer * NBP + (r0 >> 13)) * 15 + (t - 17)) * DC + c] = ext[15 + t]; }
+        const float rc = 1.0f / (float)((first && t + 1 < W) ? t + 1 : W);
+        const f32x2 m = win * rc - ext[15 + t];
+        *(GAS unsigned*)(pmb + (size_t)t * pm_pitch * 2) = pk2(m.x, m.y);
+        if (t >= 17 && (sample || last_blk)) *(GAS f32x2*)(pst + (size_t)(t - 17) * DC * 4) = ext[15 + t];
     }
 }
 __device__ __forceinline__ void mixer_phase(Frame& F, int layer) {
     const bf16* Z = (const bf16*)(F.ws + WS_Z); bf16* MIX = (bf16*)(F.ws + WS_MIX); bf16* CA = (bf16*)(F.ws + WS_CAPM); bf16* PM = CA + (size_t)MT * DC;
-    for (int id = F.vcu; id < NBP * 8 * 32; id += F.G) attn_unit(F, layer, false, id >> 8, (id >> 5) & 7, id & 31, Z, MIX);
-    for (int id = F.vcu; id < NBS * 8; id += F.G) attn_unit(F, layer, true, id >> 3, id & 7, 0, Z, MIX);
-    for (int id = F.vcu; id < (MP / 128 + NBS) * 4; id += F.G) sg_unit(F, layer, id >> 2, id & 3, Z, MIX);
+#ifndef PROBE_MIX
+#define PROBE_MIX 0
+#endif
+#define MDUP(k) _Pragma("unroll") for (int mrep_ = 0; mrep_ < 1 + ((PROBE_MIX >> (k)) & 1); ++mrep_)
+    MDUP(0) { for (int id = F.vcu; id < NBP * 8 * 32; id += F.G) attn_unit(F, layer, false, id >> 8, (id >> 5) & 7, id & 31, Z, MIX);
+    for (int id = F.vcu; id < NBS * 8; id += F.G) attn_unit(F, layer, true, id >> 3, id & 7, 0, Z, MIX); }
+    MDUP(1) for (int id = F.vcu; id < MP / 128 + NBS; id += F.G) sg_unit(F, layer, id, Z, MIX);
     const int gw = F.vcu * NWAVES + F.wave, NGW = F.G * NWAVES;
-    for (int id = gw; id < (MT / 32) * 8; id += NGW) conv_unit(F, layer, id >> 3, id & 7, Z, CA);
-    for (int id = gw; id < (MT / 32) * 8; id += NGW) { const int tb = id >> 3, cg = id & 7;
-        switch (cg >> 1) { case 0: pool_body<2>(F, layer, tb, cg, Z, PM); break; case 1: pool_body<4>(F, layer, tb, cg, Z, PM); break;
-                           case 2: pool_body<8>(F, layer, tb, cg, Z, PM); break; default: pool_body<16>(F, layer, tb, cg, Z, PM); break; } }
+    MDUP(2) for (int id = gw; id < (MT / 32) * 4; id += NGW) conv_unit(F, layer, id >> 2, id & 3, Z, CA, DC);
+    MDUP(3) for (int id = gw; id < (MT / 32) * 4; id += NGW) { const int tb = id >> 2, cq = id & 3;
+        switch (cq) { case 0: pool_body<2>(F, layer, tb, cq, Z, PM, DC); break; case 1: pool_body<4>(F, layer, tb, cq, Z, PM, DC); break;
+                      case 2: pool_body<8>(F, layer, tb, cq, Z, PM, DC); break; default: pool_body<16>(F, layer, tb, cq, Z, PM, DC); break; } }
     const int gt = F.vcu * (NWAVES * 64) + F.tid, NGT = F.G * NWAVES * 64;
     for (int i = gt; i < (NBP * 512 + NBS * TS) * 128; i += NGT) {
         const int rr = i >> 7, kv = (i >> 6) & 1, ch = i & 63;
@@ -760,24 +794,28 @@
 #else
 #define IN(k) (lo <= (k) && (k) < hi)
 #endif
+#ifndef PROBE_DUP
+#define PROBE_DUP 0
+#endif
+#define DUP(k) _Pragma("unroll") for (int rep_ = 0; rep_ < 1 + ((PROBE_DUP >> (k)) & 1); ++rep_)
 #define SEAM(k) do { if (IN(k) && IN((k) + 1)) { XcdBarrier b_ = bar; unsigned long long p_ = (unsigned long long)b_.bar; asm volatile("" : "+s"(p_)); b_.bar = (unsigned*)p_; xcd_barrier(b_); } } while (0)
 
-    if (IN(0)) { REFRESH(); p0a_phase(F); } SEAM(0);
+    if (IN(0)) DUP(8) { REFRESH(); p0a_phase(F); } SEAM(0);
     if (IN(1)) { REFRESH(); p0b_phase(F); } SEAM(1);
     for (int l = 0; l < NL; ++l) {
         const int pb = 2 + 8 * l;
-        if (IN(pb + 0)) { REFRESH(); bf16* H = (bf16*)(F.ws + WS_H); bf16* Zb = (bf16*)(F.ws + WS_Z); bf16* MIX = (bf16*)(F.ws + WS_MIX); bf16* HID = (bf16*)(F.ws + WS_HID); bf16* CAPM = (bf16*)(F.ws + WS_CAPM); (void)H; (void)Zb; (void)MIX; (void)HID; (void)CAPM; const float* mod_l = modp(F, l); unsigned char* wl = lw(F, l); (void)mod_l; (void)wl; if (l == 0) norm_phase<true>(F, INP(I_N1) + l * DM, mod_l, 0, H); else norm_phase<false>(F, INP(I_N1) + l * DM, mod_l, 0, H); } SEAM(pb + 0);
-        if (IN(pb + 1)) { REFRESH(); bf16* H = (bf16*)(F.ws + WS_H); bf16* Zb = (bf16*)(F.ws + WS_Z); bf16* MIX = (bf16*)(F.ws + WS_MIX); bf16* HID = (bf16*)(F.ws + WS_HID); bf16* CAPM = (bf16*)(F.ws + WS_CAPM); (void)H; (void)Zb; (void)MIX; (void)HID; (void)CAPM; const float* mod_l = modp(F, l); unsigned char* wl = lw(F, l); (void)mod_l; (void)wl; pg8::Gemm g{H, (const bf16*)(wl + LW_WIN), MT, DIN, DM}; pg8::StaticOrder S; S.init(MT, DIN, F.G, (int)blockIdx.x); pg8::EpiZ E{Zb};
+        if (IN(pb + 0)) DUP(0) { REFRESH(); bf16* H = (bf16*)(F.ws + WS_H); bf16* Zb = (bf16*)(F.ws + WS_Z); bf16* MIX = (bf16*)(F.ws + WS_MIX); bf16* HID = (bf16*)(F.ws + WS_HID); bf16* CAPM = (bf16*)(F.ws + WS_CAPM); (void)H; (void)Zb; (void)MIX; (void)HID; (void)CAPM; const float* mod_l = modp(F, l); unsigned char* wl = lw(F, l); (void)mod_l; (void)wl; if (l == 0) norm_phase<true>(F, INP(I_N1) + l * DM, mod_l, 0, H); else norm_phase<false>(F, INP(I_N1) + l * DM, mod_l, 0, H); } SEAM(pb + 0);
+        if (IN(pb + 1)) DUP(1) { REFRESH(); bf16* H = (bf16*)(F.ws + WS_H); bf16* Zb = (bf16*)(F.ws + WS_Z); bf16* MIX = (bf16*)(F.ws + WS_MIX); bf16* HID = (bf16*)(F.ws + WS_HID); bf16* CAPM = (bf16*)(F.ws + WS_CAPM); (void)H; (void)Zb; (void)MIX; (void)HID; (void)CAPM; const float* mod_l = modp(F, l); unsigned char* wl = lw(F, l); (void)mod_l; (void)wl; pg8::Gemm g{H, (const bf16*)(wl + LW_WIN), MT, DIN, DM}; pg8::StaticOrder S; S.init(MT, DIN, F.G, (int)blockIdx.x); pg8::EpiZ E{Zb};
             pg8::gemm_phase<pg8::EpiZ, pg8::StaticOrder, true, true>(F.lds, g, S, E); } SEAM(pb + 1);
-        if (IN(pb + 2)) { REFRESH(); bf16* H = (bf16*)(F.ws + WS_H); bf16* Zb = (bf16*)(F.ws + WS_Z); bf16* MIX = (bf16*)(F.ws + WS_MIX); bf16* HID = (bf16*)(F.ws + WS_HID); bf16* CAPM = (bf16*)(F.ws + WS_CAPM); (void)H; (void)Zb; (void)MIX; (void)HID; (void)CAPM; const float* mod_l = modp(F, l); unsigned char* wl = lw(F, l); (void)mod_l; (void)wl; mixer_phase(F, l); } SEAM(pb + 2);
-        if (IN(pb + 3)) { REFRESH(); bf16* H = (bf16*)(F.ws + WS_H); bf16* Zb = (bf16*)(F.ws + WS_Z); bf16* MIX = (bf16*)(F.ws + WS_MIX); bf16* HID = (bf16*)(F.ws + WS_HID); bf16* CAPM = (bf16*)(F.ws + WS_CAPM); (void)H; (void)Zb; (void)MIX; (void)HID; (void)CAPM; const float* mod_l = modp(F, l); unsigned char* wl = lw(F, l); (void)mod_l; (void)wl; pg8::Gemm g{CAPM, (const bf16*)(wl + LW_CPW), 2 * MT, 2 * DC, DC}; pg8::Mix2Order S{F.G, (int)blockIdx.x}; pg8::EpiMix2 E{MIX};
+        if (IN(pb + 2)) DUP(2) { REFRESH(); bf16* H = (bf16*)(F.ws + WS_H); bf16* Zb = (bf16*)(F.ws + WS_Z); bf16* MIX = (bf16*)(F.ws + WS_MIX); bf16* HID = (bf16*)(F.ws + WS_HID); bf16* CAPM = (bf16*)(F.ws + WS_CAPM); (void)H; (void)Zb; (void)MIX; (void)HID; (void)CAPM; const float* mod_l = modp(F, l); unsigned char* wl = lw(F, l); (void)mod_l; (void)wl; mixer_phase(F, l); } SEAM(pb + 2);
+        if (IN(pb + 3)) DUP(3) { REFRESH(); bf16* H = (bf16*)(F.ws + WS_H); bf16* Zb = (bf16*)(F.ws + WS_Z); bf16* MIX = (bf16*)(F.ws + WS_MIX); bf16* HID = (bf16*)(F.ws + WS_HID); bf16* CAPM = (bf16*)(F.ws + WS_CAPM); (void)H; (void)Zb; (void)MIX; (void)HID; (void)CAPM; const float* mod_l = modp(F, l); unsigned char* wl = lw(F, l); (void)mod_l; (void)wl; pg8::Gemm g{CAPM, (const bf16*)(wl + LW_CPW), 2 * MT, 2 * DC, DC}; pg8::Mix2Order S{F.G, (int)blockIdx.x}; pg8::EpiMix2 E{MIX};
             pg8::gemm_phase<pg8::EpiMix2, pg8::Mix2Order, true, true>(F.lds, g, S, E); } SEAM(pb + 3);
-        if (IN(pb + 4)) { REFRESH(); bf16* H = (bf16*)(F.ws + WS_H); bf16* Zb = (bf16*)(F.ws + WS_Z); bf16* MIX = (bf16*)(F.ws + WS_MIX); bf16* HID = (bf16*)(F.ws + WS_HID); bf16* CAPM = (bf16*)(F.ws + WS_CAPM); (void)H; (void)Zb; (void)MIX; (void)HID; (void)CAPM; const float* mod_l = modp(F, l); unsigned char* wl = lw(F, l); (void)mod_l; (void)wl; pg8::Gemm g{MIX, (const bf16*)(wl + LW_WOUT), MT, DM, DM}; pg8::StaticOrder S; S.init(MT, DM, F.G, (int)blockIdx.x); pg8::EpiRes E{F.out, mod_l + 2 * DM};
+        if (IN(pb + 4)) DUP(4) { REFRESH(); bf16* H = (bf16*)(F.ws + WS_H); bf16* Zb = (bf16*)(F.ws + WS_Z); bf16* MIX = (bf16*)(F.ws + WS_MIX); bf16* HID = (bf16*)(F.ws + WS_HID); bf16* CAPM = (bf16*)(F.ws + WS_CAPM); (void)H; (void)Zb; (void)MIX; (void)HID; (void)CAPM; const float* mod_l = modp(F, l); unsigned char* wl = lw(F, l); (void)mod_l; (void)wl; pg8::Gemm g{MIX, (const bf16*)(wl + LW_WOUT), MT, DM, DM}; pg8::StaticOrder S; S.init(MT, DM, F.G, (int)blockIdx.x); pg8::EpiRes E{F.out, mod_l + 2 * DM};
             pg8::gemm_phase<pg8::EpiRes, pg8::StaticOrder, true, true>(F.lds, g, S, E); } SEAM(pb + 4);
-        if (IN(pb + 5)) { REFRESH(); bf16* H = (bf16*)(F.ws + WS_H); bf16* Zb = (bf16*)(F.ws + WS_Z); bf16* MIX = (bf16*)(F.ws + WS_MIX); bf16* HID = (bf16*)(F.ws + WS_HID); bf16* CAPM = (bf16*)(F.ws + WS_CAPM); (void)H; (void)Zb; (void)MIX; (void)HID; (void)CAPM; const float* mod_l = modp(F, l); unsigned char* wl = lw(F, l); (void)mod_l; (void)wl; norm_phase<false>(F, INP(I_N2) + l * DM, mod_l, 3, H); } SEAM(pb + 5);
-        if (IN(pb + 6)) { REFRESH(); bf16* H = (bf16*)(F.ws + WS_H); bf16* Zb = (bf16*)(F.ws + WS_Z); bf16* MIX = (bf16*)(F.ws + WS_MIX); bf16* HID = (bf16*)(F.ws + WS_HID); bf16* CAPM = (bf16*)(F.ws + WS_CAPM); (void)H; (void)Zb; (void)MIX; (void)HID; (void)CAPM; const float* mod_l = modp(F, l); unsigned char* wl = lw(F, l); (void)mod_l; (void)wl; pg8::Gemm g{H, (const bf16*)(wl + LW_WGU), MT, 2 * DFF, DM}; pg8::StaticOrder S; S.init(MT, 2 * DFF, F.G, (int)blockIdx.x); pg8::EpiSwi E{HID};
+        if (IN(pb + 5)) DUP(5) { REFRESH(); bf16* H = (bf16*)(F.ws + WS_H); bf16* Zb = (bf16*)(F.ws + WS_Z); bf16* MIX = (bf16*)(F.ws + WS_MIX); bf16* HID = (bf16*)(F.ws + WS_HID); bf16* CAPM = (bf16*)(F.ws + WS_CAPM); (void)H; (void)Zb; (void)MIX; (void)HID; (void)CAPM; const float* mod_l = modp(F, l); unsigned char* wl = lw(F, l); (void)mod_l; (void)wl; norm_phase<false>(F, INP(I_N2) + l * DM, mod_l, 3, H); } SEAM(pb + 5);
+        if (IN(pb + 6)) DUP(6) { REFRESH(); bf16* H = (bf16*)(F.ws + WS_H); bf16* Zb = (bf16*)(F.ws + WS_Z); bf16* MIX = (bf16*)(F.ws + WS_MIX); bf16* HID = (bf16*)(F.ws + WS_HID); bf16* CAPM = (bf16*)(F.ws + WS_CAPM); (void)H; (void)Zb; (void)MIX; (void)HID; (void)CAPM; const float* mod_l = modp(F, l); unsigned char* wl = lw(F, l); (void)mod_l; (void)wl; pg8::Gemm g{H, (const bf16*)(wl + LW_WGU), MT, 2 * DFF, DM}; pg8::StaticOrder S; S.init(MT, 2 * DFF, F.G, (int)blockIdx.x); pg8::EpiSwi E{HID};
             pg8::gemm_phase<pg8::EpiSwi, pg8::StaticOrder, true, true>(F.lds, g, S, E); } SEAM(pb + 6);
-        if (IN(pb + 7)) { REFRESH(); bf16* H = (bf16*)(F.ws + WS_H); bf16* Zb = (bf16*)(F.ws + WS_Z); bf16* MIX = (bf16*)(F.ws + WS_MIX); bf16* HID = (bf16*)(F.ws + WS_HID); bf16* CAPM = (bf16*)(F.ws + WS_CAPM); (void)H; (void)Zb; (void)MIX; (void)HID; (void)CAPM; const float* mod_l = modp(F, l); unsigned char* wl = lw(F, l); (void)mod_l; (void)wl; pg8::Gemm g{HID, (const bf16*)(wl + LW_WD), MT, DM, DFF}; pg8::StaticOrder S; S.init(MT, DM, F.G, (int)blockIdx.x); pg8::EpiRes E{F.out, mod_l + 5 * DM};
+        if (IN(pb + 7)) DUP(7) { REFRESH(); bf16* H = (bf16*)(F.ws + WS_H); bf16* Zb = (bf16*)(F.ws + WS_Z); bf16* MIX = (bf16*)(F.ws + WS_MIX); bf16* HID = (bf16*)(F.ws + WS_HID); bf16* CAPM = (bf16*)(F.ws + WS_CAPM); (void)H; (void)Zb; (void)MIX; (void)HID; (void)CAPM; const float* mod_l = modp(F, l); unsigned char* wl = lw(F, l); (void)mod_l; (void)wl; pg8::Gemm g{HID, (const bf16*)(wl + LW_WD), MT, DM, DFF}; pg8::StaticOrder S; S.init(MT, DM, F.G, (int)blockIdx.x); pg8::EpiRes E{F.out, mod_l + 5 * DM};
             pg8::gemm_phase<pg8::EpiRes, pg8::StaticOrder, true, true>(F.lds, g, S, E); } SEAM(pb + 7);
     }
     if (IN(N_PHASES - 1)) { REFRESH(); final_norm_phase(F); }
```

New measurement: 13.83 ms. 1.08x faster.
